# Performance work log

Measured on AMD Instinct MI355X. Metric: run time of the kernel, lower is better.

Reference implementation:

```python
"""One inference step of a 4-layer interleaved hybrid diffusion / flow-matching trunk.

Layer i uses token mixer (i mod 4): 0 differential attention, 1 windowed GQA with sink,
2 axial-rotary GQA, 3 bidirectional HGRN2. Every layer is followed by a SwiGLU FFN. Every
sub-layer is pre-RMSNorm + adaLN (shift/scale/gate from SiLU(cond) through a per-layer linear
map). Context tokens use the learned constant c_ctx as cond and read only context tokens.
Latent tokens use c and read all context keys (from the cache) plus their latent keys.

Inputs: x_prompt (BATCH, SEQ, D_MODEL) context tokens of new requests; x_sample
(DEC_BATCH, DEC_SEQ, D_MODEL) noisy latent grid tokens; c (DEC_BATCH, D_MODEL); cached context
tensors for PAST_LEN context tokens (leading dim DEC_BATCH, second dim = layers of that mixer):
  cache_a_k (DEC_BATCH, N_LAYERS_A, PAST_LEN, 2*A_HEADS, HEAD_DIM)
  cache_a_v (DEC_BATCH, N_LAYERS_A, PAST_LEN, A_HEADS, A_VDIM)
  cache_b_k / cache_b_v (DEC_BATCH, N_LAYERS_B, PAST_LEN, GQA_KV_HEADS, HEAD_DIM)
  cache_c_k / cache_c_v (DEC_BATCH, N_LAYERS_C, PAST_LEN, GQA_KV_HEADS, HEAD_DIM)
  state_d (DEC_BATCH, N_LAYERS_D, 2, D_HEADS, D_KDIM, D_VDIM)  final context scan states (fwd, bwd)
then c_ctx (D_MODEL,) and the weights.

Returns (y_prompt, y_sample, new_a_k, new_a_v, new_b_k, new_b_v, new_c_k, new_c_v, new_state_d):
  y_prompt (BATCH, SEQ, D_MODEL), y_sample (DEC_BATCH, DEC_SEQ, D_MODEL), and the context tensors
  of group (i) in the cache layouts above with leading dim BATCH and SEQ in place of PAST_LEN.
"""
import math
import jax
import jax.numpy as jnp
from jax import lax

D_MODEL = 1024
BATCH = 32
SEQ = 256
DEPTH = 4
DEC_BATCH = 4
DEC_SEQ = 2048
PAST_LEN = 512

GRID_W = 64
N_MIXERS = 4
HEAD_DIM = 64
ROPE_THETA = 10000.0
Q_BLOCK = 128
WINDOW = 128
EPS = 1e-6
NEG_INF = -1e30
A_HEADS = D_MODEL // (2 * HEAD_DIM)
A_VDIM = 2 * HEAD_DIM
GQA_HEADS = D_MODEL // HEAD_DIM
GQA_KV_HEADS = GQA_HEADS // 4
GQA_GROUP = GQA_HEADS // GQA_KV_HEADS
D_KDIM = 128
D_HEADS = D_MODEL // D_KDIM
D_VDIM = D_MODEL // D_HEADS
D_FDIM = D_HEADS * D_KDIM
CHUNK = 64
D_FF = -(-8 * D_MODEL // (3 * 256)) * 256
N_LAYERS_A = (DEPTH + 3) // 4
N_LAYERS_B = (DEPTH + 2) // 4
N_LAYERS_C = (DEPTH + 1) // 4
N_LAYERS_D = DEPTH // 4


def rms_norm(x, gain):
    xf = x.astype(jnp.float32)
    y = xf * lax.rsqrt(jnp.mean(xf * xf, axis=-1, keepdims=True) + EPS)
    return (y * gain.astype(jnp.float32)).astype(x.dtype)


def modulate(h, shift, scale):
    return h * (1 + scale[:, None]) + shift[:, None]


def axial_rope_tables(n_tokens):
    rows = n_tokens // GRID_W
    row = jnp.repeat(jnp.arange(rows, dtype=jnp.float32), GRID_W)
    col = jnp.tile(jnp.arange(GRID_W, dtype=jnp.float32), rows)
    axis_dim = HEAD_DIM // 2
    inv_freq = ROPE_THETA ** (-jnp.arange(0, axis_dim, 2, dtype=jnp.float32) / axis_dim)
    ang = jnp.stack([row[:, None] * inv_freq, col[:, None] * inv_freq], axis=1)
    return jnp.cos(ang), jnp.sin(ang)


def apply_rope(x, cos, sin):
    b, t, h, dh = x.shape
    xr = x.reshape(b, t, h, 2, 2, dh // 4)
    x1, x2 = xr[..., 0, :], xr[..., 1, :]
    cs = cos[None, :, None].astype(x.dtype)
    sn = sin[None, :, None].astype(x.dtype)
    out = jnp.stack([x1 * cs - x2 * sn, x2 * cs + x1 * sn], axis=-2)
    return out.reshape(b, t, h, dh)


def sweep_query_blocks(fn, q):
    b, t = q.shape[:2]
    nb = t // Q_BLOCK
    qb = jnp.moveaxis(q.reshape((b, nb, Q_BLOCK) + q.shape[2:]), 1, 0)
    out = lax.map(lambda a: fn(a[0], a[1]), (qb, jnp.arange(nb)))
    return jnp.moveaxis(out, 0, 1).reshape((b, t) + out.shape[3:])


def gqa_scores(qb, k):
    return jnp.einsum('bqgrd,bsgd->bgrqs', qb, k).astype(jnp.float32) * (HEAD_DIM ** -0.5)


def gqa_values(p, v):
    return jnp.einsum('bgrqs,bsgd->bqgrd', p.astype(v.dtype), v)


def softmax_with_sink(s, sink):
    sk = jnp.broadcast_to(sink[None, :, :, None, None], s.shape[:-1] + (1,))
    return jax.nn.softmax(jnp.concatenate([sk, s], axis=-1), axis=-1)[..., 1:]


def dense_gqa(q, k, v, sink):
    def block(qb, _):
        s = gqa_scores(qb, k)
        p = jax.nn.softmax(s, axis=-1) if sink is None else softmax_with_sink(s, sink)
        return gqa_values(p, v)
    return sweep_query_blocks(block, q)


def project_gqa(h, w_qkv, q_gain, k_gain, rope):
    b, t, _ = h.shape
    q, k, v = jnp.split(h @ w_qkv, [GQA_HEADS * HEAD_DIM, (GQA_HEADS + GQA_KV_HEADS) * HEAD_DIM], axis=-1)
    q = rms_norm(q.reshape(b, t, GQA_HEADS, HEAD_DIM), q_gain)
    k = rms_norm(k.reshape(b, t, GQA_KV_HEADS, HEAD_DIM), k_gain)
    v = v.reshape(b, t, GQA_KV_HEADS, HEAD_DIM)
    if rope is not None:
        q = apply_rope(q, *rope)
        k = apply_rope(k, *rope)
    return q.reshape(b, t, GQA_KV_HEADS, GQA_GROUP, HEAD_DIM), k, v


def mixer_diff_attn(h, w_qkv, w_o, q_gain, k_gain, sub_gain, lam, lam_init, rope, ctx_k, ctx_v):
    b, t, _ = h.shape
    q, k, v = jnp.split(h @ w_qkv, [D_MODEL, 2 * D_MODEL], axis=-1)
    q = rms_norm(q.reshape(b, t, 2 * A_HEADS, HEAD_DIM), q_gain)
    k = rms_norm(k.reshape(b, t, 2 * A_HEADS, HEAD_DIM), k_gain)
    v = v.reshape(b, t, A_HEADS, A_VDIM)
    if rope is not None:
        q = apply_rope(q, *rope)
        k = apply_rope(k, *rope)
    keys, vals = (k, v) if ctx_k is None else (jnp.concatenate([ctx_k, k], axis=1), jnp.concatenate([ctx_v, v], axis=1))
    keys = keys.reshape(b, keys.shape[1], A_HEADS, 2, HEAD_DIM)
    qh = q.reshape(b, t, A_HEADS, 2, HEAD_DIM)

    def block(qb, _):
        s = jnp.einsum('bqhmd,bkhmd->bhmqk', qb, keys).astype(jnp.float32) * (HEAD_DIM ** -0.5)
        p = jax.nn.softmax(s, axis=-1)
        a = p[:, :, 0] - lam * p[:, :, 1]
        return jnp.einsum('bhqk,bkhe->bqhe', a.astype(vals.dtype), vals)

    o = sweep_query_blocks(block, qh)
    o = rms_norm(o, sub_gain) * (1.0 - lam_init)
    return o.reshape(b, t, D_MODEL) @ w_o, k, v


def mixer_window_sink(h, w_qkv, w_o, q_gain, k_gain, sink, rope, ctx_k, ctx_v):
    b, t, _ = h.shape
    q, k, v = project_gqa(h, w_qkv, q_gain, k_gain, rope)
    sink = sink.astype(jnp.float32).reshape(GQA_KV_HEADS, GQA_GROUP)
    if ctx_k is None:
        o = dense_gqa(q, k, v, sink)
    else:
        n_ctx = ctx_k.shape[1]
        pad = ((0, 0), (Q_BLOCK, Q_BLOCK), (0, 0), (0, 0))
        kp, vp = jnp.pad(k, pad), jnp.pad(v, pad)
        offs = jnp.arange(3 * Q_BLOCK) - Q_BLOCK
        qi = jnp.arange(Q_BLOCK)

        def block(qb, j):
            kb = lax.dynamic_slice_in_dim(kp, j * Q_BLOCK, 3 * Q_BLOCK, axis=1)
            vb = lax.dynamic_slice_in_dim(vp, j * Q_BLOCK, 3 * Q_BLOCK, axis=1)
            qpos = j * Q_BLOCK + qi
            kpos = j * Q_BLOCK + offs
            valid = (jnp.abs(qpos[:, None] - kpos[None, :]) <= WINDOW) & ((kpos >= 0) & (kpos < t))[None, :]
            s_band = jnp.where(valid, gqa_scores(qb, kb), NEG_INF)
            s_ctx = gqa_scores(qb, ctx_k)
            p = softmax_with_sink(jnp.concatenate([s_ctx, s_band], axis=-1), sink)
            return gqa_values(p[..., :n_ctx], ctx_v) + gqa_values(p[..., n_ctx:], vb)

        o = sweep_query_blocks(block, q)
    return o.reshape(b, t, D_MODEL) @ w_o, k, v


def mixer_axial_gqa(h, w_qkv, w_o, q_gain, k_gain, rope, ctx_k, ctx_v):
    b, t, _ = h.shape
    q, k, v = project_gqa(h, w_qkv, q_gain, k_gain, rope)
    keys, vals = (k, v) if ctx_k is None else (jnp.concatenate([ctx_k, k], axis=1), jnp.concatenate([ctx_v, v], axis=1))
    o = dense_gqa(q, keys, vals, None)
    return o.reshape(b, t, D_MODEL) @ w_o, k, v


def chunk_gla(q, k, v, log_f, s0):
    b, t, h, dk = q.shape
    n = t // CHUNK
    rs = lambda a: a.reshape(b, n, CHUNK, h, a.shape[-1]).astype(jnp.float32)
    q, k, v, log_f = rs(q), rs(k), rs(v), rs(log_f)
    cum = jnp.cumsum(log_f, axis=2)
    last = cum[:, :, -1:]
    q_dec = q * jnp.exp(cum)
    k_in = k * jnp.exp(-cum)
    k_out = k * jnp.exp(last - cum)
    mask = jnp.tril(jnp.ones((CHUNK, CHUNK), jnp.float32))
    att = jnp.einsum('bnchk,bnshk->bnhcs', q_dec, k_in) * mask
    o_intra = jnp.einsum('bnhcs,bnshv->bnchv', att, v)
    d_state = jnp.einsum('bnshk,bnshv->bnhkv', k_out, v)
    decay = jnp.exp(last[:, :, 0])

    def step(s, inp):
        dec, ds = inp
        return dec[..., None] * s + ds, s

    s_final, s_prev = lax.scan(step, s0.astype(jnp.float32), (jnp.moveaxis(decay, 1, 0), jnp.moveaxis(d_state, 1, 0)))
    s_prev = jnp.moveaxis(s_prev, 0, 1)
    o_inter = jnp.einsum('bnchk,bnhkv->bnchv', q_dec, s_prev)
    return (o_intra + o_inter).reshape(b, t, h, v.shape[-1]), s_final


def mixer_hgrn2(h, w_in, w_o, g_gain, lb, s0):
    b, t, _ = h.shape
    q, f_fwd, f_bwd, i, g = jnp.split(h @ w_in, [D_FDIM, 2 * D_FDIM, 3 * D_FDIM, 3 * D_FDIM + D_MODEL], axis=-1)
    q = jax.nn.silu(q).reshape(b, t, D_HEADS, D_KDIM)
    v = i.reshape(b, t, D_HEADS, D_VDIM)
    outs, finals = [], []
    for d, f_logit in enumerate((f_fwd, f_bwd)):
        lbd = lb[d].astype(jnp.float32)
        f = lbd + (1.0 - lbd) * jax.nn.sigmoid(f_logit.astype(jnp.float32))
        k = (1.0 - f).reshape(b, t, D_HEADS, D_KDIM)
        log_f = jnp.log(f).reshape(b, t, D_HEADS, D_KDIM)
        qd, vd = q, v
        if d == 1:
            qd, k, vd, log_f = (jnp.flip(a, axis=1) for a in (qd, k, vd, log_f))
        o, s_fin = chunk_gla(qd, k, vd, log_f, s0[:, d])
        if d == 1:
            o = jnp.flip(o, axis=1)
        outs.append(o)
        finals.append(s_fin)
    o = (outs[0] + outs[1]).astype(h.dtype)
    o = rms_norm(o, g_gain) * jax.nn.silu(g.reshape(b, t, D_HEADS, D_VDIM))
    return o.reshape(b, t, D_MODEL) @ w_o, jnp.stack(finals, axis=1)


def swiglu(h, w_gate, w_up, w_down):
    return (jax.nn.silu(h @ w_gate) * (h @ w_up)) @ w_down


def setup_inputs(seed: int = 0) -> dict:
    key = jax.random.key(seed)
    ks = iter(jax.random.split(key, 48))

    def normal(shape, scale):
        return jax.random.normal(next(ks), shape, jnp.float32) * scale

    def gain(shape):
        return 1.0 + normal(shape, 0.05)

    D = D_MODEL
    gqa_in = (GQA_HEADS + 2 * GQA_KV_HEADS) * HEAD_DIM
    return {
        'x_prompt': normal((BATCH, SEQ, D), 1.0),
        'x_sample': normal((DEC_BATCH, DEC_SEQ, D), 1.0),
        'c': normal((DEC_BATCH, D), 1.0),
        'cache_a_k': normal((DEC_BATCH, N_LAYERS_A, PAST_LEN, 2 * A_HEADS, HEAD_DIM), 1.0),
        'cache_a_v': normal((DEC_BATCH, N_LAYERS_A, PAST_LEN, A_HEADS, A_VDIM), 1.0),
        'cache_b_k': normal((DEC_BATCH, N_LAYERS_B, PAST_LEN, GQA_KV_HEADS, HEAD_DIM), 1.0),
        'cache_b_v': normal((DEC_BATCH, N_LAYERS_B, PAST_LEN, GQA_KV_HEADS, HEAD_DIM), 1.0),
        'cache_c_k': normal((DEC_BATCH, N_LAYERS_C, PAST_LEN, GQA_KV_HEADS, HEAD_DIM), 1.0),
        'cache_c_v': normal((DEC_BATCH, N_LAYERS_C, PAST_LEN, GQA_KV_HEADS, HEAD_DIM), 1.0),
        'state_d': normal((DEC_BATCH, N_LAYERS_D, 2, D_HEADS, D_KDIM, D_VDIM), 0.3),
        'c_ctx': normal((D,), 1.0),
        'norm_mix': gain((DEPTH, D)),
        'norm_ffn': gain((DEPTH, D)),
        'w_ada': normal((DEPTH, D, 6 * D), 0.5 * D ** -0.5),
        'b_ada': normal((DEPTH, 6 * D), 0.01),
        'w_ffn_gate': normal((DEPTH, D, D_FF), D ** -0.5),
        'w_ffn_up': normal((DEPTH, D, D_FF), D ** -0.5),
        'w_ffn_down': normal((DEPTH, D_FF, D), D_FF ** -0.5),
        'w_qkv_a': normal((N_LAYERS_A, D, 3 * D), D ** -0.5),
        'w_o_a': normal((N_LAYERS_A, D, D), D ** -0.5),
        'qn_a': gain((N_LAYERS_A, HEAD_DIM)),
        'kn_a': gain((N_LAYERS_A, HEAD_DIM)),
        'subln_a': gain((N_LAYERS_A, A_VDIM)),
        'lam_q1_a': normal((N_LAYERS_A, HEAD_DIM), 0.1),
        'lam_k1_a': normal((N_LAYERS_A, HEAD_DIM), 0.1),
        'lam_q2_a': normal((N_LAYERS_A, HEAD_DIM), 0.1),
        'lam_k2_a': normal((N_LAYERS_A, HEAD_DIM), 0.1),
        'w_qkv_b': normal((N_LAYERS_B, D, gqa_in), D ** -0.5),
        'w_o_b': normal((N_LAYERS_B, D, D), D ** -0.5),
        'qn_b': gain((N_LAYERS_B, HEAD_DIM)),
        'kn_b': gain((N_LAYERS_B, HEAD_DIM)),
        'sink_b': normal((N_LAYERS_B, GQA_HEADS), 0.5),
        'w_qkv_c': normal((N_LAYERS_C, D, gqa_in), D ** -0.5),
        'w_o_c': normal((N_LAYERS_C, D, D), D ** -0.5),
        'qn_c': gain((N_LAYERS_C, HEAD_DIM)),
        'kn_c': gain((N_LAYERS_C, HEAD_DIM)),
        'w_in_d': normal((N_LAYERS_D, D, 3 * D_FDIM + 2 * D), D ** -0.5),
        'w_o_d': normal((N_LAYERS_D, D, D), D ** -0.5),
        'gn_d': gain((N_LAYERS_D, D_VDIM)),
        'lb_logits_d': normal((2, DEPTH, D_FDIM), 0.5),
    }


def reference(x_prompt, x_sample, c, cache_a_k, cache_a_v, cache_b_k, cache_b_v, cache_c_k, cache_c_v,
              state_d, c_ctx, norm_mix, norm_ffn, w_ada, b_ada, w_ffn_gate, w_ffn_up, w_ffn_down,
              w_qkv_a, w_o_a, qn_a, kn_a, subln_a, lam_q1_a, lam_k1_a, lam_q2_a, lam_k2_a,
              w_qkv_b, w_o_b, qn_b, kn_b, sink_b, w_qkv_c, w_o_c, qn_c, kn_c,
              w_in_d, w_o_d, gn_d, lb_logits_d):
    rope = axial_rope_tables(x_sample.shape[1])
    cond_ctx = jax.nn.silu(c_ctx)[None]
    cond_lat = jax.nn.silu(c)
    p_lb = jax.nn.softmax(lb_logits_d.astype(jnp.float32), axis=1)
    lb_all = jnp.cumsum(p_lb, axis=1) - p_lb[:, :1]
    zero_state = jnp.zeros((x_prompt.shape[0], 2, D_HEADS, D_KDIM, D_VDIM), jnp.float32)

    xp, xs = x_prompt, x_sample
    new_a_k, new_a_v, new_b_k, new_b_v, new_c_k, new_c_v, new_d = [], [], [], [], [], [], []
    for li in range(DEPTH):
        kind, j = li % N_MIXERS, li // N_MIXERS
        mod_p = jnp.split(cond_ctx @ w_ada[li] + b_ada[li], 6, axis=-1)
        mod_s = jnp.split(cond_lat @ w_ada[li] + b_ada[li], 6, axis=-1)
        hp = modulate(rms_norm(xp, norm_mix[li]), mod_p[0], mod_p[1])
        hs = modulate(rms_norm(xs, norm_mix[li]), mod_s[0], mod_s[1])
        if kind == 0:
            lam_init = 0.8 - 0.6 * math.exp(-0.3 * li)
            lam = (jnp.exp(jnp.sum(lam_q1_a[j] * lam_k1_a[j])) - jnp.exp(jnp.sum(lam_q2_a[j] * lam_k2_a[j]))
                   + lam_init).astype(jnp.float32)
            op, kc, vc = mixer_diff_attn(hp, w_qkv_a[j], w_o_a[j], qn_a[j], kn_a[j], subln_a[j], lam, lam_init,
                                         None, None, None)
            os_, _, _ = mixer_diff_attn(hs, w_qkv_a[j], w_o_a[j], qn_a[j], kn_a[j], subln_a[j], lam, lam_init,
                                        rope, cache_a_k[:, j], cache_a_v[:, j])
            new_a_k.append(kc)
            new_a_v.append(vc)
        elif kind == 1:
            op, kc, vc = mixer_window_sink(hp, w_qkv_b[j], w_o_b[j], qn_b[j], kn_b[j], sink_b[j], None, None, None)
            os_, _, _ = mixer_window_sink(hs, w_qkv_b[j], w_o_b[j], qn_b[j], kn_b[j], sink_b[j],
                                          rope, cache_b_k[:, j], cache_b_v[:, j])
            new_b_k.append(kc)
            new_b_v.append(vc)
        elif kind == 2:
            op, kc, vc = mixer_axial_gqa(hp, w_qkv_c[j], w_o_c[j], qn_c[j], kn_c[j], None, None, None)
            os_, _, _ = mixer_axial_gqa(hs, w_qkv_c[j], w_o_c[j], qn_c[j], kn_c[j],
                                        rope, cache_c_k[:, j], cache_c_v[:, j])
            new_c_k.append(kc)
            new_c_v.append(vc)
        else:
            op, sc = mixer_hgrn2(hp, w_in_d[j], w_o_d[j], gn_d[j], lb_all[:, li], zero_state)
            os_, _ = mixer_hgrn2(hs, w_in_d[j], w_o_d[j], gn_d[j], lb_all[:, li], state_d[:, j])
            new_d.append(sc)
        xp = xp + mod_p[2][:, None] * op
        xs = xs + mod_s[2][:, None] * os_
        hp = modulate(rms_norm(xp, norm_ffn[li]), mod_p[3], mod_p[4])
        hs = modulate(rms_norm(xs, norm_ffn[li]), mod_s[3], mod_s[4])
        xp = xp + mod_p[5][:, None] * swiglu(hp, w_ffn_gate[li], w_ffn_up[li], w_ffn_down[li])
        xs = xs + mod_s[5][:, None] * swiglu(hs, w_ffn_gate[li], w_ffn_up[li], w_ffn_down[li])

    return (xp, xs, jnp.stack(new_a_k, axis=1), jnp.stack(new_a_v, axis=1), jnp.stack(new_b_k, axis=1),
            jnp.stack(new_b_v, axis=1), jnp.stack(new_c_k, axis=1), jnp.stack(new_c_v, axis=1),
            jnp.stack(new_d, axis=1))
```

## Files before the change

kernel.hip:

```cpp
#include <hip/hip_runtime.h>
#include <hip/hip_cooperative_groups.h>
#include <cstdio>
#include <cstdint>
namespace cg = cooperative_groups;
#define N_LAUNCH_MODE 1
namespace pg8 {
#define PG8_LAS __attribute__((address_space(3)))
typedef unsigned short bf16_t;
typedef short bf16x8 __attribute__((ext_vector_type(8)));
typedef float f32x4 __attribute__((ext_vector_type(4)));
typedef unsigned u32x4 __attribute__((ext_vector_type(4)));
constexpr int BM = 256, BK = 64, HALF = 128, HTB = HALF * BK * 2  , STAGE_BYTES = 8 * HTB, NXCD = 8, WGM = 8;

__host__ __device__ __forceinline__ int lds_byte(int r, int c) { const int st = (r >> 4) * 2 + (c >> 5), rr = r & 15, cc = c & 31, ob = rr * 64 + cc * 2; return st * 1024 + (ob ^ (((ob >> 9) & 1) << 5)); }
__host__ __device__ __forceinline__ void stage_rc(int b, int& R, int& C) { const int st = b / 1024, sb = b % 1024, swz = sb ^ (((sb >> 9) & 1) << 5); R = (st >> 1) * 16 + swz / 64; C = (st & 1) * 32 + (swz % 64) / 2; }
__host__ __device__ __forceinline__ int perm32(int rho) { const int n = rho >> 4, i = rho & 15; return 8 * (i >> 2) + 4 * n + (i & 3); }

struct Unit { int pm, pn, idx; };
struct Gemm { const bf16_t* A; const bf16_t* Bt; int M, N, K; };

struct StaticOrder {
    int nM, nN, nwg, G, c;
    __host__ __device__ void init(int M, int N, int G_, int c_) { nM = M / BM; nN = N / BM; nwg = nM * nN; G = G_; c = c_; }
    __host__ __device__ bool next(int i, Unit& u) const {
        const long L = (long)i * G + c; if (L >= nwg) return false;
        int wgid = (int)L; { const int q = nwg / NXCD, r = nwg % NXCD, xcd = wgid % NXCD, off = wgid / NXCD; wgid = (xcd < r ? xcd * (q + 1) : r * (q + 1) + (xcd - r) * q) + off; }
        const int nig = WGM * nN, gid = wgid / nig, fm = gid * WGM, gsz = (nM - fm) < WGM ? (nM - fm) : WGM;
        u.pm = fm + ((wgid % nig) % gsz); u.pn = (wgid % nig) / gsz; u.idx = i; return true;
    }
    __device__ __forceinline__ void a_ready(const Unit&) const {}
    __device__ __forceinline__ void done(const Unit&) const {}
};
template <class Epi, class Sched, bool ALIGN_EPI = false, bool SP2 = false, int KROT = 0>
__device__ __forceinline__ void gemm_phase(PG8_LAS unsigned char* lds, const Gemm g, const Sched& S, const Epi& E, int wid_s) {
    unsigned msk_o = ~0u; asm volatile("" : "+s"(msk_o)); int tid_l = (int)__builtin_amdgcn_mbcnt_hi(msk_o, __builtin_amdgcn_mbcnt_lo(msk_o, 0u)); tid_l += wid_s * 64;
    int wid_o = wid_s; asm volatile("" : "+s"(wid_o));
    const int tid = tid_l, wid = wid_o, lane = tid & 63, wr = wid >> 2, wc = wid & 3, fr = lane & 15, fq = lane >> 4;
    const int K = g.K, nt = K / BK;
    unsigned voffA[2], voffB[2];
#pragma unroll
    for (int i = 0; i < 2; ++i) { int R, C; stage_rc(tid * 16 + i * 8192, R, C); const int Rb = Epi::PERM ? ((R & ~31) + perm32(R & 31)) : R;
        voffA[i] = (unsigned)(R * K + C) * 2u; voffB[i] = (unsigned)(Rb * K + C) * 2u; }
    const size_t kstep = (size_t)(BK * 2);
    const size_t hstep = (size_t)HALF * K * 2;
    const size_t tstep = 2 * hstep;
    const unsigned ldsw = (unsigned)wid * 1024u;
    const int aoff = lds_byte(wr * 64 + fr, fq * 8), boff = lds_byte(wc * 32 + fr, fq * 8);
#define PG8_SA(b, h) (((b) * 2 + (h)) * HTB)
#define PG8_SB(b, h) ((4 + (b) * 2 + (h)) * HTB)
#define PG8_STAGE(bufoff, gbase, voff) do { _Pragma("unroll") for (int _i = 0; _i < 2; ++_i) \
        __builtin_amdgcn_global_load_lds((const unsigned*)((const char*)(gbase) + (voff)[_i]), (PG8_LAS unsigned*)(lds + (bufoff) + ldsw + _i * 8192), 16, 0, 0); } while (0)
#define PG8_LDA(dst, b, h) do { _Pragma("unroll") for (int m = 0; m < 4; ++m) _Pragma("unroll") for (int k = 0; k < 2; ++k) dst[m][k] = *(const PG8_LAS bf16x8*)(lds + PG8_SA(b, h) + aoff + m * 2048 + k * 1024); } while (0)
#define PG8_LDB(dst, b, h) do { _Pragma("unroll") for (int n = 0; n < 2; ++n) _Pragma("unroll") for (int k = 0; k < 2; ++k) dst[n][k] = *(const PG8_LAS bf16x8*)(lds + PG8_SB(b, h) + boff + n * 2048 + k * 1024); } while (0)
#define PG8_MMA(ai, bj, At, Bt) do { __builtin_amdgcn_s_setprio(1); _Pragma("unroll") for (int m = 0; m < 4; ++m) _Pragma("unroll") for (int n = 0; n < 2; ++n) _Pragma("unroll") for (int k = 0; k < 2; ++k) \
        acc[ai][bj][m][n] = __builtin_amdgcn_mfma_f32_16x16x32_bf16(Bt[n][k], At[m][k], acc[ai][bj][m][n], 0, 0, 0); __builtin_amdgcn_s_setprio(0); } while (0)
#define PG8_WAIT_V(n) asm volatile("s_waitcnt vmcnt(" #n ")" ::: "memory")
#define PG8_WAIT_L(n) asm volatile("s_waitcnt lgkmcnt(" #n ")" ::: "memory")
#define PG8_BAR __builtin_amdgcn_s_barrier()
#define PG8_SCHED __builtin_amdgcn_sched_barrier(0)
    Unit cur, nxt; int ui = 0;
    if (!S.next(0, cur)) return;
    f32x4 acc[2][2][4][2];
#pragma unroll
    for (int a = 0; a < 2; ++a)
#pragma unroll
        for (int b = 0; b < 2; ++b)
#pragma unroll
            for (int m = 0; m < 4; ++m)
#pragma unroll
                for (int n = 0; n < 2; ++n) acc[a][b][m][n] = (f32x4){0.f, 0.f, 0.f, 0.f};
    bf16x8 At[4][2], B0[2][2], B1[2][2];
    const char* cA = (const char*)g.A + (size_t)cur.pm * tstep; const char* cB = (const char*)g.Bt + (size_t)cur.pn * tstep;
    if constexpr (KROT != 0) { cA += (size_t)KROT * kstep; cB += (size_t)KROT * kstep; }
    S.a_ready(cur);
    if constexpr (SP2) {
        PG8_STAGE(PG8_SB(0, 0), cB, voffB); PG8_STAGE(PG8_SB(0, 1), cB + hstep, voffB); PG8_STAGE(PG8_SA(0, 0), cA, voffA); PG8_STAGE(PG8_SA(0, 1), cA + hstep, voffA);
        if (wr == 1) PG8_BAR;
        PG8_WAIT_V(2); PG8_BAR;
        PG8_STAGE(PG8_SB(1, 0), cB + kstep, voffB); PG8_STAGE(PG8_SA(1, 0), cA + kstep, voffA); PG8_STAGE(PG8_SB(1, 1), cB + hstep + kstep, voffB);
        PG8_WAIT_V(6); PG8_BAR;
    } else {
        PG8_STAGE(PG8_SB(0, 0), cB, voffB); PG8_STAGE(PG8_SA(0, 0), cA, voffA); PG8_STAGE(PG8_SB(0, 1), cB + hstep, voffB); PG8_STAGE(PG8_SA(0, 1), cA + hstep, voffA);
        if (wr == 1) PG8_BAR;
        PG8_WAIT_V(4); PG8_BAR;
        PG8_STAGE(PG8_SB(1, 0), cB + kstep, voffB); PG8_STAGE(PG8_SA(1, 0), cA + kstep, voffA); PG8_STAGE(PG8_SB(1, 1), cB + hstep + kstep, voffB);
        PG8_WAIT_V(6); PG8_BAR;
    }
    for (;;) {
        const bool has_next = S.next(ui + 1, nxt);
        const char* nA = has_next ? (const char*)g.A + (size_t)nxt.pm * tstep : cA; const char* nB = has_next ? (const char*)g.Bt + (size_t)nxt.pn * tstep : cB;
        for (int t = 0; t < nt; t += 2) {
            const bool last = (t == nt - 2);
            const char* a1 = cA + (size_t)(t + 1) * kstep;
            if constexpr (KROT != 0) { if (t + 2 + KROT == nt) { cA -= (size_t)nt * kstep; cB -= (size_t)nt * kstep; } }
            const char* a2 = last ? nA : cA + (size_t)(t + 2) * kstep; const char* b2 = last ? nB : cB + (size_t)(t + 2) * kstep;
            const char* a3 = a2 + kstep; const char* b3 = b2 + kstep;
            if (last && has_next) S.a_ready(nxt);
            if constexpr (SP2) {
            PG8_LDB(B0, 0, 0); PG8_LDB(B1, 0, 1); PG8_SCHED; PG8_LDA(At, 0, 0); PG8_STAGE(PG8_SA(1, 1), a1 + hstep, voffA);
            PG8_WAIT_V(8); PG8_WAIT_L(0); PG8_BAR; PG8_MMA(0, 0, At, B0); PG8_MMA(0, 1, At, B1); PG8_BAR; PG8_SCHED;
            PG8_LDA(At, 0, 1); PG8_STAGE(PG8_SB(0, 0), b2, voffB); PG8_STAGE(PG8_SB(0, 1), b2 + hstep, voffB); PG8_STAGE(PG8_SA(0, 0), a2, voffA);
            PG8_WAIT_V(8); PG8_WAIT_L(0); PG8_BAR; PG8_MMA(1, 0, At, B0); PG8_MMA(1, 1, At, B1); PG8_BAR; PG8_SCHED;
            PG8_LDB(B0, 1, 0); PG8_LDB(B1, 1, 1); PG8_SCHED; PG8_LDA(At, 1, 0); PG8_STAGE(PG8_SA(0, 1), a2 + hstep, voffA);
            PG8_WAIT_V(8); PG8_WAIT_L(0); PG8_BAR; PG8_MMA(0, 0, At, B0); PG8_MMA(0, 1, At, B1); PG8_BAR; PG8_SCHED;
            PG8_LDA(At, 1, 1); PG8_STAGE(PG8_SB(1, 0), b3, voffB); PG8_STAGE(PG8_SB(1, 1), b3 + hstep, voffB); PG8_STAGE(PG8_SA(1, 0), a3, voffA);
            PG8_WAIT_V(8); PG8_WAIT_L(0); PG8_BAR; PG8_MMA(1, 0, At, B0); PG8_MMA(1, 1, At, B1); PG8_BAR; PG8_SCHED;
            } else {
            PG8_LDB(B0, 0, 0); PG8_SCHED; PG8_LDA(At, 0, 0); PG8_STAGE(PG8_SA(1, 1), a1 + hstep, voffA);
            PG8_WAIT_L(8); PG8_BAR; PG8_WAIT_L(0); PG8_MMA(0, 0, At, B0); PG8_BAR; PG8_SCHED;
            PG8_LDB(B1, 0, 1); PG8_STAGE(PG8_SB(0, 0), b2, voffB);
            PG8_BAR; PG8_WAIT_L(0); PG8_MMA(0, 1, At, B1); PG8_BAR;
            PG8_LDA(At, 0, 1); PG8_STAGE(PG8_SA(0, 0), a2, voffA);
            PG8_BAR; PG8_WAIT_L(0); PG8_MMA(1, 0, At, B0); PG8_BAR; PG8_SCHED;
            PG8_STAGE(PG8_SB(0, 1), b2 + hstep, voffB);
            PG8_WAIT_V(6); PG8_BAR; PG8_MMA(1, 1, At, B1); PG8_BAR;
            PG8_LDB(B0, 1, 0); PG8_SCHED; PG8_LDA(At, 1, 0); PG8_STAGE(PG8_SA(0, 1), a2 + hstep, voffA);
            PG8_WAIT_L(8); PG8_BAR; PG8_WAIT_L(0); PG8_MMA(0, 0, At, B0); PG8_BAR; PG8_SCHED;
            PG8_LDB(B1, 1, 1); PG8_STAGE(PG8_SB(1, 0), b3, voffB);
            PG8_BAR; PG8_WAIT_L(0); PG8_MMA(0, 1, At, B1); PG8_BAR;
            PG8_LDA(At, 1, 1); PG8_STAGE(PG8_SA(1, 0), a3, voffA);
            PG8_BAR; PG8_WAIT_L(0); PG8_MMA(1, 0, At, B0); PG8_BAR; PG8_SCHED;
            PG8_STAGE(PG8_SB(1, 1), b3 + hstep, voffB);
            PG8_WAIT_V(6); PG8_BAR; PG8_MMA(1, 1, At, B1); PG8_BAR;
            }
        }
        if constexpr (ALIGN_EPI) { if (wr == 0) PG8_BAR; }
        if constexpr (!Epi::AFTER_DRAIN) { E(acc, cur, wr, wc, fr, fq); S.done(cur); }
        if (!has_next) break;
#pragma unroll
        for (int a = 0; a < 2; ++a)
#pragma unroll
            for (int b = 0; b < 2; ++b)
#pragma unroll
                for (int m = 0; m < 4; ++m)
#pragma unroll
                    for (int n = 0; n < 2; ++n) acc[a][b][m][n] = (f32x4){0.f, 0.f, 0.f, 0.f};
        cur = nxt; cA = nA; cB = nB; ++ui;
        if constexpr (ALIGN_EPI) { if (wr == 1) PG8_BAR; }
    }
    PG8_WAIT_V(0);
    if constexpr (!ALIGN_EPI) { if (wr == 0) PG8_BAR; }
    PG8_BAR;
    if constexpr (Epi::AFTER_DRAIN) { E.fused(acc, cur, wr, wc, fr, fq, lds, wid, lane); S.done(cur); }
#undef PG8_SA
#undef PG8_SB
#undef PG8_STAGE
#undef PG8_LDA
#undef PG8_LDB
#undef PG8_MMA
#undef PG8_WAIT_V
#undef PG8_WAIT_L
#undef PG8_BAR
#undef PG8_SCHED
}
}
#define LAS __attribute__((address_space(3)))
typedef unsigned short bf16_t;
typedef float f32x4 __attribute__((ext_vector_type(4)));
typedef float f32x2 __attribute__((ext_vector_type(2)));
typedef float f32x16 __attribute__((ext_vector_type(16)));
typedef short bf16x8 __attribute__((ext_vector_type(8)));
typedef unsigned u32x4 __attribute__((ext_vector_type(4)));
typedef unsigned u32x2 __attribute__((ext_vector_type(2)));
typedef LAS unsigned char* ldsp_t;

constexpr int D = 1024, MROWS = 16384, MP = 8192, DFF = 2816;
constexpr float EPS = 1e-6f;
constexpr float C2 = 0.125f * 1.4426950408889634f;
constexpr float LOG2E = 1.4426950408889634f;

constexpr size_t OUT_X = 0, OUT_AK = 16777216, OUT_AV = 25165824, OUT_BK = 33554432, OUT_BV = 35651584, OUT_CK = 37748736, OUT_CV = 39845888, OUT_SD = 41943040;

constexpr size_t MiB = 1u << 20;
constexpr size_t WS_MODP = 150 * MiB + 192 * MiB;
constexpr size_t WS_TAB = 5 * MiB;
constexpr size_t WS_BIAS = WS_TAB + 512 * 1024;
constexpr size_t WS_ROPE = WS_BIAS + 1 * MiB;
constexpr size_t WS_SMALL = WS_ROPE + 16 * 1024;
constexpr size_t WS_RSS = 7 * MiB;
constexpr size_t WS_W = 10 * MiB;
constexpr size_t W_FF1 = WS_W;
constexpr size_t W_FF2 = W_FF1 + 44 * MiB;
constexpr size_t W_QKVA = W_FF2 + 22 * MiB;
constexpr size_t W_O = W_QKVA + 6 * MiB;
constexpr size_t W_QKVB = W_O + 8 * MiB;
constexpr size_t W_QKVC = W_QKVB + 3 * MiB;
constexpr size_t W_IND = W_QKVC + 3 * MiB;
constexpr size_t WS_CTX = 106 * MiB;
constexpr size_t CTX_KA = WS_CTX, CTX_VA = WS_CTX + 4 * MiB, CTX_KB = WS_CTX + 8 * MiB, CTX_VB = WS_CTX + 9 * MiB, CTX_KC = WS_CTX + 10 * MiB, CTX_VC = WS_CTX + 11 * MiB;
constexpr size_t WS_XS = 118 * MiB;
constexpr size_t WS_BIG = 150 * MiB;
constexpr size_t WS_XB = 342 * MiB;
constexpr size_t WS_END = 374 * MiB;
constexpr size_t B_Q = WS_BIG, B_K = WS_BIG + 32 * MiB, B_V = WS_BIG + 64 * MiB, B_O = WS_BIG + 96 * MiB;
constexpr size_t B_H = WS_BIG;
constexpr size_t B_DQ = WS_BIG, B_DV = WS_BIG + 32 * MiB, B_DG = WS_BIG + 64 * MiB, B_DLF = WS_BIG + 96 * MiB  , B_DOB = WS_BIG + 160 * MiB;

constexpr int SV_QNA = 0, SV_KNA = 64, SV_SUBLN = 128, SV_QNB = 256, SV_KNB = 320, SV_SINK = 384, SV_QNC = 448, SV_KNC = 512, SV_GND = 576, SV_LAM = 704, SV_OSC = 705, SV_LB = 1024;
constexpr int LDS_BYTES = 147456;
constexpr int NTHREADS = 512;

struct Params {
    const float* in[40];
    float* out;
    unsigned char* ws;
    int ph_lo, ph_hi;
};

typedef __bf16 bf16x2_t __attribute__((ext_vector_type(2)));
__device__ __forceinline__ unsigned cvt_pk(float lo, float hi) { const f32x2 v = {lo, hi}; const bf16x2_t b = __builtin_convertvector(v, bf16x2_t); return __builtin_bit_cast(unsigned, b); }
__device__ __forceinline__ unsigned short f2bf(float f) { return (unsigned short)(cvt_pk(f, 0.f) & 0xffffu); }
__device__ __forceinline__ float bf2f(unsigned short b) { return __builtin_bit_cast(float, (unsigned)b << 16); }
__device__ __forceinline__ float fast_exp(float x) { return __builtin_amdgcn_exp2f(x * LOG2E); }
__device__ __forceinline__ float silu_f(float x) { return x * __builtin_amdgcn_rcpf(1.f + fast_exp(-x)); }
__device__ __forceinline__ float sigmoid_f(float x) { return __builtin_amdgcn_rcpf(1.f + fast_exp(-x)); }
__device__ __forceinline__ float max3f(float a, float b, float c) { float r; asm("v_max3_f32 %0, %1, %2, %3" : "=v"(r) : "v"(a), "v"(b), "v"(c)); return r; }
__device__ __forceinline__ int crow(int r, int hi) { return (r & 3) + 8 * (r >> 2) + 4 * hi; }
__device__ __forceinline__ int grp_of_pm(int pm) { return pm < 32 ? 0 : 1 + ((pm - 32) >> 3); }
__device__ __forceinline__ float rstd_of(const float* rss, int row) { const f32x4 s = *(const f32x4*)(rss + (size_t)row * 4); return rsqrtf(((s.x + s.y) + (s.z + s.w)) * (1.f / 1024.f) + EPS); }
__device__ __forceinline__ float lane_xor16(float v) { const auto r = __builtin_amdgcn_permlane16_swap(__float_as_uint(v), __float_as_uint(v), false, false); const int l = __builtin_amdgcn_mbcnt_hi(~0u, __builtin_amdgcn_mbcnt_lo(~0u, 0u)); return __uint_as_float((l & 16) ? r[0] : r[1]); }
__device__ __forceinline__ float lane_xor32(float v) { const auto r = __builtin_amdgcn_permlane32_swap(__float_as_uint(v), __float_as_uint(v), false, false); const int l = __builtin_amdgcn_mbcnt_hi(~0u, __builtin_amdgcn_mbcnt_lo(~0u, 0u)); return __uint_as_float((l & 32) ? r[0] : r[1]); }
__device__ __forceinline__ float wave_sum(float v) {
    v += __uint_as_float((unsigned)__builtin_amdgcn_mov_dpp((int)__float_as_uint(v), 0xB1, 0xF, 0xF, true));
    v += __uint_as_float((unsigned)__builtin_amdgcn_mov_dpp((int)__float_as_uint(v), 0x4E, 0xF, 0xF, true));
    v += __uint_as_float((unsigned)__builtin_amdgcn_mov_dpp((int)__float_as_uint(v), 0x141, 0xF, 0xF, true));
    v += __uint_as_float((unsigned)__builtin_amdgcn_mov_dpp((int)__float_as_uint(v), 0x140, 0xF, 0xF, true));
    v += lane_xor16(v);
    v += lane_xor32(v);
    return v;
}
#define WG_BARRIER() __syncthreads()
__device__ __forceinline__ int fresh_tid(int wid_s) { unsigned m = ~0u; asm volatile("" : "+s"(m)); const int l = (int)__builtin_amdgcn_mbcnt_hi(m, __builtin_amdgcn_mbcnt_lo(m, 0u)); return wid_s * 64 + l; }
#define FRESH_TID(w) fresh_tid(w)
#define LAUNDER_S(p) asm volatile("" : "+s"(p))
#define OPAQUE_PTR(T, name, src) size_t name##_z = 0; LAUNDER_S(name##_z); T name = (src) + name##_z

using pg8::Unit;

__device__ __forceinline__ unsigned dpp_xor1(unsigned v) { return (unsigned)__builtin_amdgcn_mov_dpp((int)v, 0xB1, 0xF, 0xF, true); }
__device__ __forceinline__ unsigned dpp_xor2(unsigned v) { return (unsigned)__builtin_amdgcn_mov_dpp((int)v, 0x4E, 0xF, 0xF, true); }
template <int LAYER> struct EpiQKV {
    static constexpr bool PERM = true, AFTER_DRAIN = false;
    unsigned char* ws_; float* out_; int li;
    __device__ __forceinline__ void operator()(const f32x4 (&acc)[2][2][4][2], const Unit& u, int wr, int wc, int fr_, int fq_) const {
        int fr = fr_, fq = fq_; asm volatile("" : "+v"(fr), "+v"(fq));
        constexpr int NKT = (LAYER == 0) ? 4 : 1, KH = (LAYER == 0) ? 16 : 4, VH = (LAYER == 0) ? 8 : 4, DV = (LAYER == 0) ? 128 : 64;
        const int pn = u.pn, kind = pn < 4 ? 0 : (pn < 4 + NKT ? 1 : 2);
        const int g = grp_of_pm(u.pm); const bool sample = u.pm >= 32;
        OPAQUE_PTR(unsigned char*, ws, ws_); OPAQUE_PTR(float*, outp, out_);
        const float* rss = (const float*)(ws + WS_RSS) + (size_t)(2 * li) * MROWS * 4;
        const float* bias = (const float*)(ws + WS_BIAS) + (size_t)(2 * li) * 5 * 5632; constexpr int nstride = 5632;
        const float* sv = (const float*)(ws + WS_SMALL);
        const float* qg = sv + (li == 0 ? SV_QNA : (li == 1 ? SV_QNB : SV_QNC)); const float* kg = qg + 64;
        bf16_t* Q = (bf16_t*)(ws + B_Q); bf16_t* Kp = (bf16_t*)(ws + B_K); bf16_t* Ks = (bf16_t*)(ws + B_K + 16 * MiB); bf16_t* Vtp = (bf16_t*)(ws + B_V); bf16_t* Vts = (bf16_t*)(ws + B_V + 16 * MiB);
        float* outK = outp + (li == 0 ? OUT_AK : (li == 1 ? OUT_BK : OUT_CK)); float* outV = outp + (li == 0 ? OUT_AV : (li == 1 ? OUT_BV : OUT_CV));
        float rsv[2][4];
#pragma unroll
        for (int ai = 0; ai < 2; ++ai)
#pragma unroll
            for (int m = 0; m < 4; ++m) rsv[ai][m] = rstd_of(rss, u.pm * 256 + ai * 128 + wr * 64 + m * 16 + fr);
        float ifr[2][4];
#pragma unroll
        for (int n = 0; n < 2; ++n)
#pragma unroll
            for (int e = 0; e < 4; ++e) ifr[n][e] = __builtin_amdgcn_exp2f(-(float)(8 * (fq & 1) + 4 * n + e) * (13.287712379549449f / 16.f)) * 0.15915494309189535f;
        const float sgn = (fq & 2) ? 1.f : -1.f;
        f32x4 bv[2][2], gv[2][2];
#pragma unroll
        for (int bj = 0; bj < 2; ++bj)
#pragma unroll
            for (int n = 0; n < 2; ++n) {
                bv[bj][n] = *(const f32x4*)(bias + (size_t)g * nstride + pn * 256 + bj * 128 + wc * 32 + 8 * fq + 4 * n);
                gv[bj][n] = (kind < 2) ? *(const f32x4*)((kind == 0 ? qg : kg) + 32 * bj + 8 * fq + 4 * n) : (f32x4){1.f, 1.f, 1.f, 1.f};
            }
#pragma unroll
        for (int ai = 0; ai < 2; ++ai)
#pragma unroll
            for (int m = 0; m < 4; ++m) {
                const int row = u.pm * 256 + ai * 128 + wr * 64 + m * 16 + fr;
                const float rs = rsv[ai][m];
                const int b = sample ? ((row - MP) >> 11) : (row >> 8), t = sample ? ((row - MP) & 2047) : (row & 255);
                const int T = sample ? 2048 : 256;
                f32x4 v[2][2];
#pragma unroll
                for (int bj = 0; bj < 2; ++bj)
#pragma unroll
                    for (int n = 0; n < 2; ++n) v[bj][n] = acc[ai][bj][m][n] * rs + bv[bj][n];
                if (kind < 2) {
                    float ss = 0.f;
#pragma unroll
                    for (int bj = 0; bj < 2; ++bj)
#pragma unroll
                        for (int n = 0; n < 2; ++n) { const f32x4 x = v[bj][n]; ss += (x.x * x.x + x.y * x.y) + (x.z * x.z + x.w * x.w); }
                    ss += lane_xor16(ss); ss += lane_xor32(ss);
                    const float r = rsqrtf(ss * (1.f / 64.f) + EPS);
#pragma unroll
                    for (int bj = 0; bj < 2; ++bj)
#pragma unroll
                        for (int n = 0; n < 2; ++n) v[bj][n] = v[bj][n] * r * gv[bj][n];
                    if (sample) {
#pragma unroll
                        for (int bj = 0; bj < 2; ++bj) {
                            const float idx = (float)(bj ? (t & 63) : (t >> 6));
#pragma unroll
                            for (int n = 0; n < 2; ++n)
#pragma unroll
                                for (int e = 0; e < 4; ++e) {
                                    const float mine = v[bj][n][e];
                                    const auto sw = __builtin_amdgcn_permlane32_swap(__float_as_uint(mine), __float_as_uint(mine), false, false);
                                    const float other = __uint_as_float(fq & 2 ? sw[0] : sw[1]);
                                    const float rev = idx * ifr[n][e];
                                    v[bj][n][e] = mine * __builtin_amdgcn_cosf(rev) + sgn * other * __builtin_amdgcn_sinf(rev);
                                }
                        }
                    }
                    if (kind == 0) {
                        bf16_t* dst = Q + (size_t)row * 1024 + (pn * 4 + wc) * 64 + 8 * fq;
#pragma unroll
                        for (int bj = 0; bj < 2; ++bj) { const f32x4 x = v[bj][0] * C2, y = v[bj][1] * C2; u32x4 w; w.x = cvt_pk(x.x, x.y); w.y = cvt_pk(x.z, x.w); w.z = cvt_pk(y.x, y.y); w.w = cvt_pk(y.z, y.w); *(u32x4*)(dst + 32 * bj) = w; }
                    } else {
                        const int kh = (pn - 4) * 4 + wc;
                        bf16_t* dst = (sample ? Ks : Kp) + ((size_t)(b * KH + kh) * T + t) * 64 + 8 * fq;
#pragma unroll
                        for (int bj = 0; bj < 2; ++bj) { const f32x4 x = v[bj][0], y = v[bj][1]; u32x4 w; w.x = cvt_pk(x.x, x.y); w.y = cvt_pk(x.z, x.w); w.z = cvt_pk(y.x, y.y); w.w = cvt_pk(y.z, y.w); *(u32x4*)(dst + 32 * bj) = w;
                            if (!sample) { float* o = outK + (size_t)row * (KH * 64) + kh * 64 + 32 * bj + 8 * fq; *(f32x4*)o = x; *(f32x4*)(o + 4) = y; } }
                    }
                } else {
#pragma unroll
                    for (int bj = 0; bj < 2; ++bj) {
                        const int lcol = (pn - 4 - NKT) * 256 + 64 * wc + 32 * bj + 8 * fq;
                        const int vh = lcol / DV, d0 = lcol % DV;
                        const f32x4 x = v[bj][0], y = v[bj][1];
                        if (!sample) { float* o = outV + (size_t)row * (VH * DV) + lcol; *(f32x4*)o = x; *(f32x4*)(o + 4) = y; }
                        unsigned p0 = cvt_pk(x.x, x.y), p1 = cvt_pk(x.z, x.w), p2 = cvt_pk(y.x, y.y), p3 = cvt_pk(y.z, y.w);
                        const bool odd = fr & 1, hi2 = fr & 2;
                        const unsigned r0 = dpp_xor1(odd ? p0 : p1), r1 = dpp_xor1(odd ? p2 : p3);
                        const unsigned a0 = odd ? r0 : p0, a1 = odd ? p1 : r0, a2 = odd ? r1 : p2, a3 = odd ? p3 : r1;
                        const unsigned q0 = dpp_xor2(hi2 ? a0 : a2), q1 = dpp_xor2(hi2 ? a1 : a3);
                        const unsigned f0 = hi2 ? q0 : a0, f1 = hi2 ? q1 : a1, f2 = hi2 ? a2 : q0, f3 = hi2 ? a3 : q1;
                        u32x2 wlo, whi;
                        wlo.x = (f0 & 0xffffu) | (f1 << 16); wlo.y = (f2 & 0xffffu) | (f3 << 16); whi.x = (f0 >> 16) | (f1 & 0xffff0000u); whi.y = (f2 >> 16) | (f3 & 0xffff0000u);
                        bf16_t* dst = (sample ? Vts : Vtp) + ((size_t)(b * VH + vh) * DV + d0 + 2 * (fr & 3)) * T + (t & ~3);
                        *(u32x2*)dst = wlo; *(u32x2*)(dst + T) = whi;
                    }
                }
            }
    }
};

struct EpiInD {
    static constexpr bool PERM = true, AFTER_DRAIN = false;
    unsigned char* ws_;
    __device__ __forceinline__ void operator()(const f32x4 (&acc)[2][2][4][2], const Unit& u, int wr, int wc, int fr_, int fq_) const {
        int fr = fr_, fq = fq_; asm volatile("" : "+v"(fr), "+v"(fq));
        const int pn = u.pn, kind = pn >> 2;
        const int grp = grp_of_pm(u.pm);
        OPAQUE_PTR(unsigned char*, ws, ws_);
        const float* rss = (const float*)(ws + WS_RSS) + (size_t)6 * MROWS * 4;
        const float* bias = (const float*)(ws + WS_BIAS) + (size_t)6 * 5 * 5632; constexpr int nstride = 5632;
        const float* lbv = (const float*)(ws + WS_SMALL) + SV_LB;
        bf16_t* q = (bf16_t*)(ws + B_DQ); bf16_t* v = (bf16_t*)(ws + B_DV); bf16_t* g = (bf16_t*)(ws + B_DG); _Float16* lf = (_Float16*)(ws + B_DLF);
        float rs[2][4];
#pragma unroll
        for (int ai = 0; ai < 2; ++ai)
#pragma unroll
            for (int m = 0; m < 4; ++m) rs[ai][m] = rstd_of(rss, u.pm * 256 + ai * 128 + wr * 64 + m * 16 + fr);
        f32x4 bva[2][2], lba[2][2];
#pragma unroll
        for (int bj = 0; bj < 2; ++bj)
#pragma unroll
            for (int n = 0; n < 2; ++n) {
                bva[bj][n] = *(const f32x4*)(bias + (size_t)grp * nstride + pn * 256 + bj * 128 + wc * 32 + 8 * fq + 4 * n);
                lba[bj][n] = (kind == 1 || kind == 2) ? *(const f32x4*)(lbv + (kind - 1) * 1024 + (pn & 3) * 256 + 64 * wc + 32 * bj + 8 * fq + 4 * n) : (f32x4){0.f, 0.f, 0.f, 0.f};
            }
#pragma unroll
        for (int bj = 0; bj < 2; ++bj) {
            const int lcol = (pn & 3) * 256 + 64 * wc + 32 * bj + 8 * fq;
#pragma unroll
            for (int ai = 0; ai < 2; ++ai)
#pragma unroll
                for (int m = 0; m < 4; ++m) {
                    const int row = u.pm * 256 + ai * 128 + wr * 64 + m * 16 + fr;
                    f32x4 x = acc[ai][bj][m][0] * rs[ai][m] + bva[bj][0], y = acc[ai][bj][m][1] * rs[ai][m] + bva[bj][1];
                    if (kind == 1 || kind == 2) {
                        typedef _Float16 h8 __attribute__((ext_vector_type(8)));
                        h8 o;
#pragma unroll
                        for (int e = 0; e < 4; ++e) { const float l0 = lba[bj][0][e], l1 = lba[bj][1][e];
                            o[e] = (_Float16)__builtin_amdgcn_logf(l0 + (1.f - l0) * sigmoid_f(x[e]));
                            o[4 + e] = (_Float16)__builtin_amdgcn_logf(l1 + (1.f - l1) * sigmoid_f(y[e])); }
                        *(h8*)(lf + (size_t)row * 2048 + (kind - 1) * 1024 + lcol) = o;
                    } else {
                        if (kind == 0) { x.x = silu_f(x.x); x.y = silu_f(x.y); x.z = silu_f(x.z); x.w = silu_f(x.w); y.x = silu_f(y.x); y.y = silu_f(y.y); y.z = silu_f(y.z); y.w = silu_f(y.w); }
                        bf16_t* dst = (kind == 0 ? q : (kind == 3 ? v : g)) + (size_t)row * 1024 + lcol;
                        u32x4 w; w.x = cvt_pk(x.x, x.y); w.y = cvt_pk(x.z, x.w); w.z = cvt_pk(y.x, y.y); w.w = cvt_pk(y.z, y.w); *(u32x4*)dst = w;
                    }
                }
        }
    }
};

constexpr int EPI_LDS = 131072, EPI_SLOT = 2048, EPI_MAXU = 6;
__device__ __forceinline__ void stage_epi_rb(ldsp_t lds, const pg8::StaticOrder& S, const float* rss, const float* bias, int nstride, int wid_s) {
    const int tid = FRESH_TID(wid_s);
    for (int i = 0; i < EPI_MAXU; ++i) {
        Unit u; if (!S.next(i, u)) break;
        LAS float* sp = (LAS float*)(lds + EPI_LDS + i * EPI_SLOT);
        if (tid < 256) sp[tid] = rstd_of(rss, u.pm * 256 + tid);
        else sp[tid] = bias[(size_t)grp_of_pm(u.pm) * nstride + u.pn * 256 + (tid - 256)];
    }
    WG_BARRIER();
}

struct EpiSwiGLU {
    static constexpr bool PERM = true, AFTER_DRAIN = false;
    unsigned char* ws_; int li; ldsp_t lds_;
    __device__ __forceinline__ void operator()(const f32x4 (&acc)[2][2][4][2], const Unit& u, int wr, int wc, int fr_, int fq_) const {
        int fr = fr_, fq = fq_; asm volatile("" : "+v"(fr), "+v"(fq));
        const int pn = u.pn;
        OPAQUE_PTR(unsigned char*, ws, ws_);
        const LAS float* sp = (const LAS float*)(lds_ + EPI_LDS + u.idx * EPI_SLOT);
        bf16_t* H = (bf16_t*)(ws + B_H);
        float rs[2][4];
#pragma unroll
        for (int ai = 0; ai < 2; ++ai)
#pragma unroll
            for (int m = 0; m < 4; ++m) rs[ai][m] = sp[ai * 128 + wr * 64 + m * 16 + fr];
        f32x4 bga[2], bua[2];
#pragma unroll
        for (int n = 0; n < 2; ++n) { const LAS float* bp = sp + 256 + wc * 32 + 8 * fq + 4 * n; bga[n] = *(const LAS f32x4*)(bp); bua[n] = *(const LAS f32x4*)(bp + 128); }
#pragma unroll
        for (int ai = 0; ai < 2; ++ai)
#pragma unroll
            for (int m = 0; m < 4; ++m) {
                const int row = u.pm * 256 + ai * 128 + wr * 64 + m * 16 + fr;
                u32x4 w;
#pragma unroll
                for (int n = 0; n < 2; ++n) {
                    const f32x4 gt = acc[ai][0][m][n] * rs[ai][m] + bga[n], up = acc[ai][1][m][n] * rs[ai][m] + bua[n];
                    const float h0 = silu_f(gt.x) * up.x, h1 = silu_f(gt.y) * up.y, h2 = silu_f(gt.z) * up.z, h3 = silu_f(gt.w) * up.w;
                    if (n == 0) { w.x = cvt_pk(h0, h1); w.y = cvt_pk(h2, h3); } else { w.z = cvt_pk(h0, h1); w.w = cvt_pk(h2, h3); }
                }
                *(u32x4*)(H + (size_t)row * DFF + pn * 128 + wc * 32 + 8 * fq) = w;
            }
    }
};

struct EpiRes {
    static constexpr bool PERM = true, AFTER_DRAIN = true;
    const float* xin_p; const float* xin_s; unsigned char* ws_; float* out_; int li; int ffn;
    __device__ __forceinline__ void fused(f32x4 (&acc)[2][2][4][2], const Unit& u, int wr, int wc, int fr_, int fq_, PG8_LAS unsigned char* lds, int wid, int lane) const {
        int fr = fr_, fq = fq_; asm volatile("" : "+v"(fr), "+v"(fq));
        const int pn = u.pn, grp = grp_of_pm(u.pm);
        OPAQUE_PTR(unsigned char*, ws, ws_); OPAQUE_PTR(float*, X, out_);
        const float* TAB = (const float*)(ws + WS_TAB);
        const float* gate = TAB + (size_t)li * 5 * 4096 + (ffn ? 3072 : 1024);
        const float* cs = ffn ? (li < 3 ? TAB + (size_t)(li + 1) * 5 * 4096 : (const float*)nullptr) : TAB + (size_t)li * 5 * 4096 + 2048;
        bf16_t* xs = (bf16_t*)(ws + WS_XS);
        float* rss_out = (float*)(ws + WS_RSS) + (size_t)(ffn ? (li < 3 ? 2 * li + 2 : 7) : 2 * li + 1) * MROWS * 4;
        LAS float* P = (LAS float*)lds;
        const bool src_f32 = (li == 0 && !ffn), dst_f32 = (li == 3 && ffn);
        const float* xbase = (u.pm < 32) ? (xin_p + (size_t)(u.pm * 256) * 1024) : (xin_s + (size_t)(u.pm * 256 - MP) * 1024);
        bf16_t* xb = (bf16_t*)(ws + WS_XB) + (size_t)(u.pm * 256) * 1024;
        float* xo = X + (size_t)(u.pm * 256) * 1024;
        float ss[2][4];
#pragma unroll
        for (int ai = 0; ai < 2; ++ai)
#pragma unroll
            for (int m = 0; m < 4; ++m) ss[ai][m] = 0.f;
#pragma unroll
        for (int bj = 0; bj < 2; ++bj) {
            asm volatile("" ::: "memory");
            const int col = pn * 256 + bj * 128 + wc * 32 + 8 * fq;
            const f32x4 g0 = *(const f32x4*)(gate + (size_t)grp * 4096 + col), g1 = *(const f32x4*)(gate + (size_t)grp * 4096 + col + 4);
            const f32x4 c0 = cs ? *(const f32x4*)(cs + (size_t)grp * 4096 + col) : (f32x4){0.f, 0.f, 0.f, 0.f}, c1 = cs ? *(const f32x4*)(cs + (size_t)grp * 4096 + col + 4) : (f32x4){0.f, 0.f, 0.f, 0.f};
#pragma unroll
            for (int ai = 0; ai < 2; ++ai)
#pragma unroll
                for (int m = 0; m < 4; ++m) {
                    const int rl = ai * 128 + wr * 64 + m * 16 + fr;
                    f32x4 x0, x1;
                    if (src_f32) { x0 = *(const f32x4*)(xbase + (size_t)rl * 1024 + col); x1 = *(const f32x4*)(xbase + (size_t)rl * 1024 + col + 4); }
                    else { const u32x4 w = *(const u32x4*)(xb + (size_t)rl * 1024 + col);
                        x0 = (f32x4){bf2f(w.x & 0xffff), bf2f(w.x >> 16), bf2f(w.y & 0xffff), bf2f(w.y >> 16)}; x1 = (f32x4){bf2f(w.z & 0xffff), bf2f(w.z >> 16), bf2f(w.w & 0xffff), bf2f(w.w >> 16)}; }
                    const f32x4 n0 = x0 + g0 * acc[ai][bj][m][0], n1 = x1 + g1 * acc[ai][bj][m][1];
                    { if (dst_f32) { *(f32x4*)(xo + (size_t)rl * 1024 + col) = n0; *(f32x4*)(xo + (size_t)rl * 1024 + col + 4) = n1; }
                                else { u32x4 w; w.x = cvt_pk(n0.x, n0.y); w.y = cvt_pk(n0.z, n0.w); w.z = cvt_pk(n1.x, n1.y); w.w = cvt_pk(n1.z, n1.w); *(u32x4*)(xb + (size_t)rl * 1024 + col) = w; } }
                    if (cs) {
                        ss[ai][m] += ((n0.x * n0.x + n0.y * n0.y) + (n0.z * n0.z + n0.w * n0.w)) + ((n1.x * n1.x + n1.y * n1.y) + (n1.z * n1.z + n1.w * n1.w));
                        const f32x4 y0 = n0 * c0, y1 = n1 * c1; u32x4 w; w.x = cvt_pk(y0.x, y0.y); w.y = cvt_pk(y0.z, y0.w); w.z = cvt_pk(y1.x, y1.y); w.w = cvt_pk(y1.z, y1.w);
                        *(u32x4*)(xs + (size_t)(u.pm * 256 + rl) * 1024 + col) = w;
                    }
                }
        }
        if (cs) {
#pragma unroll
            for (int ai = 0; ai < 2; ++ai)
#pragma unroll
                for (int m = 0; m < 4; ++m) { float t = ss[ai][m]; t += lane_xor16(t); t += lane_xor32(t); if (fq == 0) P[(ai * 128 + wr * 64 + m * 16 + fr) * 4 + wc] = t; }
            WG_BARRIER();
            const int tid = wid * 64 + lane;
            if (tid < 256) { const f32x4 p = *(const LAS f32x4*)(P + tid * 4); rss_out[(size_t)(u.pm * 256 + tid) * 4 + pn] = (p.x + p.y) + (p.z + p.w); }
            WG_BARRIER();
        }
    }
};

struct AttnArgs {
    const bf16_t* Q; const bf16_t* Kp; const bf16_t* Ks; const bf16_t* Vtp; const bf16_t* Vts; const bf16_t* cK; const bf16_t* cVt; bf16_t* O;
    const float* sink; int window; float lam; float osc; const float* subln;
};

#define AT_MFMA(a, b, c) __builtin_amdgcn_mfma_f32_32x32x16_bf16(a, b, c, 0, 0, 0)
#define AT_PIN(x) asm volatile("" : "+v"(x))
#define AT_SB() __builtin_amdgcn_sched_barrier(0)
template <int MODE>
__device__ __forceinline__ void attn_unit_rs(ldsp_t lds, const AttnArgs& A, int stream, int b, int hd, int qb, int wid_s) {
    constexpr int DV = MODE == 0 ? 128 : 64, KH = MODE == 0 ? 16 : 4, VH = MODE == 0 ? 8 : 4, NS = MODE == 0 ? 2 : 1, NDB = DV / 32, NPV = 4 * NDB, VPRE = MODE == 0 ? 4 : 8;
    constexpr int NSLOT = MODE == 1 ? 6 : 3, AHEAD = MODE == 1 ? 2 : 1;
    constexpr bool NIC = MODE == 1;
    constexpr int NVL = DV / 64, KBYTES = 64 * 144, VBYTES = DV * 144, STAGE = NS * KBYTES + VBYTES;
    int wid_o = wid_s; asm volatile("" : "+s"(wid_o));
    const int tid = FRESH_TID(wid_s), lane = tid & 63, wid = wid_o, l31 = lane & 31, hi = lane >> 5;
    const int T = stream ? 2048 : 256, base_row = stream ? MP + b * 2048 : b * 256;
    const int msub = MODE == 0 ? (wid & 1) : 0, rb = MODE == 0 ? (wid >> 1) : (wid >> 2);
    const int qhead = MODE == 0 ? 2 * hd + msub : 4 * hd + (wid & 3);
    const int qrow0 = qb * (MODE == 0 ? 128 : 64) + rb * 32;
    const int nctx = stream ? 8 : 0;
    int tlo = 0, thi = T / 64;
    if (A.window && stream) { tlo = qb - 2 < 0 ? 0 : qb - 2; thi = (qb + 2 > 31 ? 31 : qb + 2) + 1; }
    const int NT = nctx + (thi - tlo);
    const bf16_t* Kown = stream ? A.Ks : A.Kp; const bf16_t* Vown = stream ? A.Vts : A.Vtp;
    u32x4 kreg[NS], vreg[NVL];
    auto load_tile = [&](int j) {
        const bool isctx = j < nctx; const int tt = isctx ? j : tlo + (j - nctx); const int TT = isctx ? 512 : T;
        const bf16_t* kb = isctx ? A.cK : Kown; const bf16_t* vb = isctx ? A.cVt : Vown;
#pragma unroll
        for (int s = 0; s < NS; ++s) { const int kh = MODE == 0 ? 2 * hd + s : hd; kreg[s] = *(const u32x4*)(kb + ((size_t)(b * KH + kh) * TT + 64 * tt) * 64 + tid * 8); }
#pragma unroll
        for (int i = 0; i < NVL; ++i) { const int d = (tid >> 3) + 64 * i; vreg[i] = *(const u32x4*)(vb + ((size_t)(b * VH + hd) * DV + d) * TT + 64 * tt + (tid & 7) * 8); }
    };
    auto store_tile = [&](int boff) {
        ldsp_t base = lds + boff;
#pragma unroll
        for (int s = 0; s < NS; ++s) *(LAS u32x4*)(base + s * KBYTES + (tid >> 3) * 144 + (tid & 7) * 16) = kreg[s];
#pragma unroll
        for (int i = 0; i < NVL; ++i) { ldsp_t p = base + NS * KBYTES + ((tid >> 3) + 64 * i) * 144 + (tid & 6) * 16 + (tid & 1) * 8;
            *(LAS u32x2*)(p) = (u32x2){vreg[i].x, vreg[i].y}; *(LAS u32x2*)(p + 16) = (u32x2){vreg[i].z, vreg[i].w}; }
    };
    auto slot = [&](int t) { return (t % NSLOT) * STAGE; };
    load_tile(0);
    bf16x8 qf[4];
    {
        const bf16_t* qp = A.Q + (size_t)(base_row + qrow0 + l31) * 1024 + qhead * 64 + hi * 8;
#pragma unroll
        for (int ds = 0; ds < 4; ++ds) qf[ds] = *(const bf16x8*)(qp + ds * 16);
    }
    constexpr float THR = 4.f;
    float mrun, lrun; bool first;
    if (A.sink) { mrun = A.sink[qhead] * LOG2E; lrun = hi == 0 ? 1.f : 0.f; first = false; } else { mrun = 0.f; lrun = 0.f; first = true; }
    f32x16 negm;
#pragma unroll
    for (int r = 0; r < 16; ++r) negm[r] = -mrun;
    f32x16 o[NDB];
#pragma unroll
    for (int i = 0; i < NDB; ++i) o[i] = f32x16{};
    ldsp_t kp0 = lds + msub * KBYTES + l31 * 144 + hi * 16;
    ldsp_t vp0 = lds + NS * KBYTES + l31 * 144 + hi * 16;
    auto mask_tile = [&](f32x16& C0, f32x16& C1, int j) {
        if (A.window && stream && j >= nctx) {
            const int tt = tlo + (j - nctx), qpos = qrow0 + l31;
            if (tt == qb - 2) {
                int th = qpos - 128 - 64 * tt - 4 * hi; asm volatile("" : "+v"(th));
#pragma unroll
                for (int r = 0; r < 16; ++r) { const int cr = (r & 3) + 8 * (r >> 2); if (cr < th) C0[r] = -1e30f; if (cr + 32 < th) C1[r] = -1e30f; }
            } else if (tt == qb + 2) {
                int th = qpos + 128 - 64 * tt - 4 * hi; asm volatile("" : "+v"(th));
#pragma unroll
                for (int r = 0; r < 16; ++r) { const int cr = (r & 3) + 8 * (r >> 2); if (cr > th) C0[r] = -1e30f; if (cr + 32 > th) C1[r] = -1e30f; }
            }
        }
    };
    auto row_max = [&](f32x16& C0, f32x16& C1) {
        asm volatile("s_nop 15\n\ts_nop 7" : "+v"(C0), "+v"(C1));
        float a = max3f(C0[0], C0[1], C1[0]), bb = max3f(C0[2], C0[3], C1[1]); a = max3f(a, C1[2], C1[3]);
#pragma unroll
        for (int r = 4; r < 16; r += 4) { a = max3f(a, C0[r], C0[r + 1]); bb = max3f(bb, C0[r + 2], C0[r + 3]); a = max3f(a, C1[r], C1[r + 1]); bb = max3f(bb, C1[r + 2], C1[r + 3]); }
        float mx = max3f(a, bb, bb);
        const auto rr = __builtin_amdgcn_permlane32_swap(__float_as_uint(mx), __float_as_uint(mx), false, false);
        return fmaxf(__uint_as_float(rr[0]), __uint_as_float(rr[1]));
    };
    auto step_end = [&]() { asm volatile("s_waitcnt lgkmcnt(0)\n\ts_barrier" ::: "memory"); };
    f32x16 pA0, pA1, pB0, pB1;
    store_tile(slot(0)); if (NT > 1) load_tile(1);
    if (AHEAD == 2) { if (NT > 1) store_tile(slot(1)); if (NT > 2) load_tile(2); }
    step_end();
    {
        bf16x8 kf[8];
#pragma unroll
        for (int g = 0; g < 8; ++g) kf[g] = *(const LAS bf16x8*)(kp0 + (g & 1) * 4608 + (g >> 1) * 32);
#pragma unroll
        for (int ds = 0; ds < 4; ++ds) { pA0 = AT_MFMA(kf[2 * ds], qf[ds], ds == 0 ? (NIC ? negm : f32x16{}) : pA0); pA1 = AT_MFMA(kf[2 * ds + 1], qf[ds], ds == 0 ? (NIC ? negm : f32x16{}) : pA1); }
        mask_tile(pA0, pA1, 0);
        const float mx = NIC ? row_max(pA0, pA1) : row_max(pA0, pA1) - mrun;
        if (first || __any(mx > THR)) {
            const float dl = first ? mx : fmaxf(mx, 0.f);
            mrun += dl;
            if (NIC) {
#pragma unroll
                for (int r = 0; r < 16; ++r) { pA0[r] -= dl; pA1[r] -= dl; negm[r] = -mrun; }
            }
            lrun *= __builtin_amdgcn_exp2f(-dl);
        }
        { const float nm = NIC ? 0.f : -mrun;
#pragma unroll
        for (int r = 0; r < 16; ++r) { pA0[r] = __builtin_amdgcn_exp2f(NIC ? pA0[r] : pA0[r] + nm); pA1[r] = __builtin_amdgcn_exp2f(NIC ? pA1[r] : pA1[r] + nm); } }
        if (NT > AHEAD) store_tile(slot(AHEAD));
        if (NT > AHEAD + 1) load_tile(AHEAD + 1);
        step_end();
    }
    u32x4 pw[4]; bf16x8 vfr[NPV];
#define AT_VRD(i, vb_) do { const int k_ = (i) / NDB, db_ = (i) % NDB; vfr[i] = *(const LAS bf16x8*)((vb_) + db_ * 4608 + k_ * 32); } while (0)
#define AT_VF(i) vfr[i]
#define AT_PWF(k) __builtin_bit_cast(bf16x8, pw[k])
    auto step = [&](f32x16& C0, f32x16& C1, f32x16& P0, f32x16& P1, int j) __attribute__((always_inline)) {
        if (j + AHEAD < NT) store_tile(slot(j + AHEAD));
        if (j + AHEAD + 1 < NT) load_tile(j + AHEAD + 1);
        bf16x8 kf[8];
        ldsp_t kb_ = kp0 + slot(j); ldsp_t vb_ = vp0 + slot(j - 1);
        kf[0] = *(const LAS bf16x8*)(kb_); kf[1] = *(const LAS bf16x8*)(kb_ + 4608);
        AT_SB();
        float sacc = 0.f;
#define AT_GA(g, CN, P) do { if ((g) + 2 < 8) kf[((g) + 2) & 7] = *(const LAS bf16x8*)(kb_ + (((g) + 2) & 1) * 4608 + (((g) + 2) >> 1) * 32); if ((g) < VPRE) AT_VRD(((g) < VPRE ? (g) : 0), vb_); AT_SB(); \
        CN = AT_MFMA(kf[g], qf[(g) >> 1], (g) < 2 ? (NIC ? negm : f32x16{}) : CN); \
        sacc += P[4 * ((g) & 3)]; sacc += P[4 * ((g) & 3) + 1]; sacc += P[4 * ((g) & 3) + 2]; sacc += P[4 * ((g) & 3) + 3]; \
        pw[(g) >> 1][2 * ((g) & 1)] = cvt_pk(P[4 * ((g) & 3)], P[4 * ((g) & 3) + 1]); pw[(g) >> 1][2 * ((g) & 1) + 1] = cvt_pk(P[4 * ((g) & 3) + 2], P[4 * ((g) & 3) + 3]); \
        AT_PIN(pw[(g) >> 1]); AT_PIN(sacc); AT_SB(); } while (0)
        AT_GA(0, C0, P0); AT_GA(1, C1, P0); AT_GA(2, C0, P0); AT_GA(3, C1, P0); AT_GA(4, C0, P1); AT_GA(5, C1, P1); AT_GA(6, C0, P1); AT_GA(7, C1, P1);
        lrun += sacc;
        mask_tile(C0, C1, j);
        const float mx = NIC ? row_max(C0, C1) : row_max(C0, C1) - mrun;
        bool resc = false; float alpha = 1.f;
        if (__builtin_expect(__any(mx > THR), 0)) {
            const float dl = fmaxf(mx, 0.f);
            mrun += dl;
            if (NIC) {
#pragma unroll
                for (int r = 0; r < 16; ++r) { C0[r] -= dl; C1[r] -= dl; negm[r] = -mrun; }
            }
            alpha = __builtin_amdgcn_exp2f(-dl); lrun *= alpha; resc = true;
        }
        float nm = NIC ? 0.f : -mrun; AT_PIN(nm);
        AT_SB();
        constexpr int EPG = 32 / NPV;
#pragma unroll
        for (int i = 0; i < NPV; ++i) {
            if (i + VPRE < NPV) { AT_VRD((i + VPRE < NPV ? i + VPRE : 0), vb_); AT_SB(); }
            o[i % NDB] = AT_MFMA(AT_VF(i), AT_PWF(i / NDB), o[i % NDB]);
            f32x16& X = (i * EPG) < 16 ? C0 : C1;
#pragma unroll
            for (int e = 0; e < EPG; ++e) X[(i * EPG + e) & 15] = __builtin_amdgcn_exp2f(NIC ? X[(i * EPG + e) & 15] : X[(i * EPG + e) & 15] + nm);
            AT_PIN(X); AT_SB();
        }
        if (resc) {
#pragma unroll
            for (int d = 0; d < NDB; ++d)
#pragma unroll
                for (int r = 0; r < 16; ++r) o[d][r] *= alpha;
        }
        if (AHEAD == 1 || (j & 1) == 0) step_end();
    };
    auto drain = [&](f32x16& P0, f32x16& P1) __attribute__((always_inline)) {
        ldsp_t vb_ = vp0 + slot(NT - 1);
        float sacc = 0.f;
#pragma unroll
        for (int r = 0; r < 16; ++r) sacc += P0[r] + P1[r];
        lrun += sacc;
#pragma unroll
        for (int k = 0; k < 4; ++k) { const f32x16& P = k < 2 ? P0 : P1; const int s8 = 8 * (k & 1);
            pw[k] = (u32x4){cvt_pk(P[s8], P[s8 + 1]), cvt_pk(P[s8 + 2], P[s8 + 3]), cvt_pk(P[s8 + 4], P[s8 + 5]), cvt_pk(P[s8 + 6], P[s8 + 7])}; }
#pragma unroll
        for (int i = 0; i < NPV; ++i) { AT_VRD(i, vb_); o[i % NDB] = AT_MFMA(AT_VF(i), AT_PWF(i / NDB), o[i % NDB]); }
    };
    int j = 1;
    for (; j + 1 < NT; j += 2) { step(pB0, pB1, pA0, pA1, j); step(pA0, pA1, pB0, pB1, j + 1); }
    if (j < NT) { step(pB0, pB1, pA0, pA1, j); drain(pB0, pB1); } else drain(pA0, pA1);
    asm volatile("s_waitcnt lgkmcnt(0)\n\ts_barrier" ::: "memory");
#undef AT_VRD
#undef AT_VF
#undef AT_PWF
#undef AT_GA
    const float ltot = lrun + __shfl_xor(lrun, 32);
    const float inv = 1.f / ltot;
    bf16_t* orow = A.O + (size_t)(base_row + qrow0 + l31) * 1024;
    if (MODE == 1) {
        bf16_t* dst = orow + qhead * 64;
#pragma unroll
        for (int db = 0; db < NDB; ++db)
#pragma unroll
            for (int g4 = 0; g4 < 4; ++g4) { u32x2 w; w.x = cvt_pk(o[db][4 * g4] * inv, o[db][4 * g4 + 1] * inv); w.y = cvt_pk(o[db][4 * g4 + 2] * inv, o[db][4 * g4 + 3] * inv);
                *(u32x2*)(dst + 32 * db + 8 * g4 + 4 * hi) = w; }
    } else {
        LAS float* X = (LAS float*)lds + (size_t)rb * 4096;
        if (msub == 1) {
            const float sc = inv * A.lam;
#pragma unroll
            for (int db = 0; db < NDB; ++db)
#pragma unroll
                for (int r = 0; r < 16; ++r) X[(db * 16 + r) * 64 + lane] = o[db][r] * sc;
        }
        WG_BARRIER();
        if (msub == 0) {
            float ss = 0.f;
#pragma unroll
            for (int db = 0; db < NDB; ++db)
#pragma unroll
                for (int r = 0; r < 16; ++r) { const float v = o[db][r] * inv - X[(db * 16 + r) * 64 + lane]; o[db][r] = v; ss += v * v; }
            ss += lane_xor32(ss);
            const float rn = rsqrtf(ss * (1.f / 128.f) + EPS) * A.osc;
            bf16_t* dst = orow + hd * 128;
#pragma unroll
            for (int db = 0; db < NDB; ++db)
#pragma unroll
                for (int g4 = 0; g4 < 4; ++g4) { const int d0 = 32 * db + 8 * g4 + 4 * hi; const f32x4 sg = *(const f32x4*)(A.subln + d0);
                    u32x2 w; w.x = cvt_pk(o[db][4 * g4] * rn * sg.x, o[db][4 * g4 + 1] * rn * sg.y); w.y = cvt_pk(o[db][4 * g4 + 2] * rn * sg.z, o[db][4 * g4 + 3] * rn * sg.w);
                    *(u32x2*)(dst + d0) = w; }
        }
        WG_BARRIER();
    }
}

constexpr int G_QD = 0, G_KIN = 17408, G_KOT = 34816, G_VT = 52224, G_ATT = 60928, G_ST0 = 70144, G_ST1 = 87552, G_DEC = 104960, G_SEG = 105472  ;
struct GlaArgs { const bf16_t* q; const bf16_t* v; const _Float16* lf; bf16_t* o_f; bf16_t* o_b; const float* s0; float* sout; };

struct GlaRegs { _Float16 rl[16]; bf16_t rq[16]; u32x4 rv; };
__device__ __forceinline__ void gla_fetch(const GlaArgs& A, GlaRegs& R, int uc, int n, int tid) {
    const int sk = tid & 127, seg = tid >> 7, vt_t = tid >> 3, vt_ch = tid & 7;
    const int st_ = uc < 128 ? 1 : 0, v_ = st_ ? uc : uc - 128, b_ = v_ >> 5, h_ = (v_ >> 2) & 7, d_ = (v_ >> 1) & 1, vh_ = v_ & 1;
    const int nc_ = st_ ? 32 : 4, br_ = st_ ? MP + b_ * 2048 : b_ * 256;
    const int cidx = d_ ? nc_ - 1 - n : n; const int row0 = br_ + cidx * 64;
    const _Float16* lp = A.lf + (size_t)row0 * 2048 + d_ * 1024 + h_ * 128 + sk;
    const bf16_t* qp = A.q + (size_t)row0 * 1024 + h_ * 128 + sk;
#pragma unroll
    for (int i = 0; i < 16; ++i) { const int p = 16 * seg + i, t = d_ ? 63 - p : p; R.rl[i] = lp[(size_t)t * 2048]; R.rq[i] = qp[(size_t)t * 1024]; }
    R.rv = *(const u32x4*)(A.v + (size_t)(row0 + vt_t) * 1024 + h_ * 128 + vh_ * 64 + vt_ch * 8);
}
__device__ __forceinline__ void gla_unit(ldsp_t lds, const GlaArgs& A, int ucode, int unext, GlaRegs& R, int wid_s) {
    const int stream = ucode < 128 ? 1 : 0, uv = stream ? ucode : ucode - 128, b = uv >> 5, h = (uv >> 2) & 7, dir = (uv >> 1) & 1, vhalf = uv & 1;
    int wid_o = wid_s; asm volatile("" : "+s"(wid_o));
    const int tid = FRESH_TID(wid_s), lane = tid & 63, wid = wid_o, l31 = lane & 31, hi = lane >> 5;
    const int kb = wid & 3, vb = wid >> 2;
    const int T = stream ? 2048 : 256, NC = T / 64, base_row = stream ? MP + b * 2048 : b * 256;
    const int sk = tid & 127, seg = tid >> 7;
    const int vt_t = tid >> 3, vt_ch = tid & 7;
    f32x16 S = f32x16{};
    if (stream) {
        const float* sp = A.s0 + ((size_t)(b * 2 + dir) * 8 + h) * 16384;
#pragma unroll
        for (int r = 0; r < 16; ++r) S[r] = sp[(32 * kb + crow(r, hi)) * 128 + vhalf * 64 + 32 * vb + l31];
    }
    auto publish = [&](int which) {
        ldsp_t st = lds + (which ? G_ST1 : G_ST0) + (32 * vb + l31) * 272;
#pragma unroll
        for (int g4 = 0; g4 < 4; ++g4) { u32x2 w; w.x = cvt_pk(S[4 * g4], S[4 * g4 + 1]); w.y = cvt_pk(S[4 * g4 + 2], S[4 * g4 + 3]); *(LAS u32x2*)(st + (32 * kb + 8 * g4 + 4 * hi) * 2) = w; }
    };
    publish(0);
    int cur = 0;
    bf16_t* obuf = dir ? A.o_b : A.o_f;
    for (int n = 0; n < NC; ++n) {
        const int cidx = dir ? NC - 1 - n : n; const int row0 = base_row + cidx * 64;
        float c[16], kk[16]; float run = 1.f;
#pragma unroll
        for (int i = 0; i < 16; ++i) { const float f = __builtin_amdgcn_exp2f((float)R.rl[i]); kk[i] = 1.f - f; run *= f; c[i] = run; }
        *(LAS float*)(lds + G_SEG + (seg * 128 + sk) * 4) = run;
        {
            ldsp_t p = lds + G_VT + (vt_ch * 8) * 136 + vt_t * 2;
            *(LAS bf16_t*)(p) = (bf16_t)(R.rv.x & 0xffff); *(LAS bf16_t*)(p + 136) = (bf16_t)(R.rv.x >> 16);
            *(LAS bf16_t*)(p + 2 * 136) = (bf16_t)(R.rv.y & 0xffff); *(LAS bf16_t*)(p + 3 * 136) = (bf16_t)(R.rv.y >> 16);
            *(LAS bf16_t*)(p + 4 * 136) = (bf16_t)(R.rv.z & 0xffff); *(LAS bf16_t*)(p + 5 * 136) = (bf16_t)(R.rv.z >> 16);
            *(LAS bf16_t*)(p + 6 * 136) = (bf16_t)(R.rv.w & 0xffff); *(LAS bf16_t*)(p + 7 * 136) = (bf16_t)(R.rv.w >> 16);
        }
        WG_BARRIER();
        {
            const float s0 = *(const LAS float*)(lds + G_SEG + (0 * 128 + sk) * 4), s1 = *(const LAS float*)(lds + G_SEG + (1 * 128 + sk) * 4);
            const float s2 = *(const LAS float*)(lds + G_SEG + (2 * 128 + sk) * 4), s3 = *(const LAS float*)(lds + G_SEG + (3 * 128 + sk) * 4);
            const float tot = (s0 * s1) * (s2 * s3);
            const float pre = seg == 0 ? 1.f : (seg == 1 ? s0 : (seg == 2 ? s0 * s1 : s0 * s1 * s2));
            if (seg == 0) *(LAS float*)(lds + G_DEC + sk * 4) = tot;
            const f32x2 pre2 = {pre, pre}, tot2 = {tot, tot};
            unsigned ko[8];
#pragma unroll
            for (int i = 0; i < 16; i += 2) {
                const f32x2 e = (f32x2){c[i], c[i + 1]} * pre2;
                const f32x2 r = {__builtin_amdgcn_rcpf(e.x), __builtin_amdgcn_rcpf(e.y)};
                const unsigned qw = (unsigned)R.rq[i] | ((unsigned)R.rq[i + 1] << 16);
                const f32x2 qf = {__builtin_bit_cast(float, qw << 16), __builtin_bit_cast(float, qw & 0xffff0000u)};
                const f32x2 qd = qf * e, ki = (f32x2){kk[i], kk[i + 1]} * r, kt = ki * tot2;
                const unsigned wq = cvt_pk(qd.x, qd.y), wk = cvt_pk(ki.x, ki.y);
                const int p0 = 16 * seg + i, t0 = dir ? 63 - p0 : p0, t1 = dir ? t0 - 1 : t0 + 1;
                *(LAS bf16_t*)(lds + G_QD + t0 * 272 + sk * 2) = (bf16_t)(wq & 0xffff);
                *(LAS bf16_t*)(lds + G_QD + t1 * 272 + sk * 2) = (bf16_t)(wq >> 16);
                *(LAS bf16_t*)(lds + G_KIN + t0 * 272 + sk * 2) = (bf16_t)(wk & 0xffff);
                *(LAS bf16_t*)(lds + G_KIN + t1 * 272 + sk * 2) = (bf16_t)(wk >> 16);
                ko[i >> 1] = dir ? cvt_pk(kt.y, kt.x) : cvt_pk(kt.x, kt.y);
            }
            ldsp_t kp = lds + G_KOT + sk * 136 + (dir ? 48 - 16 * seg : 16 * seg) * 2;
#pragma unroll
            for (int j = 0; j < 4; ++j) { const u32x2 w = dir ? (u32x2){ko[7 - 2 * j - 1], ko[7 - 2 * j]} : (u32x2){ko[2 * j], ko[2 * j + 1]};
                *(LAS u32x2*)(kp + 8 * j) = dir ? (u32x2){ko[7 - 2 * j], ko[7 - 2 * j - 1]} : w; }
        }
        { int fu = n + 1 < NC ? ucode : unext; const int fn = n + 1 < NC ? n + 1 : 0; asm volatile("" : "+s"(fu)); if (fu >= 0) gla_fetch(A, R, fu, fn, tid); }
        WG_BARRIER();
        if (wid < 3) {
            const int cb = dir == 0 ? (wid >= 1 ? 1 : 0) : (wid == 2 ? 1 : 0);
            const int sb = dir == 0 ? (wid == 2 ? 1 : 0) : (wid >= 1 ? 1 : 0);
            f32x16 a = f32x16{};
#pragma unroll
            for (int half = 0; half < 2; ++half) {
                bf16x8 fa[4], fb[4];
#pragma unroll
                for (int k4 = 0; k4 < 4; ++k4) { const int ks = 4 * half + k4;
                    fa[k4] = *(const LAS bf16x8*)(lds + G_QD + (32 * cb + l31) * 272 + ks * 32 + hi * 16);
                    fb[k4] = *(const LAS bf16x8*)(lds + G_KIN + (32 * sb + l31) * 272 + ks * 32 + hi * 16); }
#pragma unroll
                for (int k4 = 0; k4 < 4; ++k4) a = __builtin_amdgcn_mfma_f32_32x32x16_bf16(fa[k4], fb[k4], a, 0, 0, 0);
                __builtin_amdgcn_sched_group_barrier(0x100, 8, 0);
                __builtin_amdgcn_sched_group_barrier(0x008, 4, 0);
            }
            const int s = 32 * sb + l31;
#pragma unroll
            for (int r = 0; r < 16; ++r) { const int cc = 32 * cb + crow(r, hi); const bool keep = dir == 0 ? (cc >= s) : (cc <= s);
                *(LAS bf16_t*)(lds + G_ATT + cc * 144 + s * 2) = f2bf(keep ? a[r] : 0.f); }
        } else if (wid == 3) {
            const int cb = dir == 0 ? 0 : 1, sb = dir == 0 ? 1 : 0;
            ldsp_t p = lds + G_ATT + (32 * cb + l31) * 144 + (32 * sb + 16 * hi) * 2;
            *(LAS u32x4*)(p) = (u32x4){0u, 0u, 0u, 0u}; *(LAS u32x4*)(p + 16) = (u32x4){0u, 0u, 0u, 0u};
        }
        WG_BARRIER();
        if (wid < 4) {
            const int cb = wid & 1, vbo = wid >> 1;
            f32x16 a = f32x16{};
            {
                bf16x8 fa[4]; u32x2 vx[4], vy[4];
#pragma unroll
                for (int ks = 0; ks < 4; ++ks) {
                    fa[ks] = *(const LAS bf16x8*)(lds + G_ATT + (32 * cb + l31) * 144 + ks * 32 + hi * 16);
                    ldsp_t p = lds + G_VT + (32 * vbo + l31) * 136 + ks * 32 + hi * 16;
                    vx[ks] = *(const LAS u32x2*)(p); vy[ks] = *(const LAS u32x2*)(p + 8);
                }
#pragma unroll
                for (int ks = 0; ks < 4; ++ks) a = __builtin_amdgcn_mfma_f32_32x32x16_bf16(fa[ks], __builtin_bit_cast(bf16x8, (u32x4){vx[ks].x, vx[ks].y, vy[ks].x, vy[ks].y}), a, 0, 0, 0);
                __builtin_amdgcn_sched_group_barrier(0x100, 8, 0);
                __builtin_amdgcn_sched_group_barrier(0x008, 4, 0);
            }
            ldsp_t stp = lds + (cur ? G_ST1 : G_ST0);
#pragma unroll
            for (int half = 0; half < 2; ++half) {
                bf16x8 fa[4], fb[4];
#pragma unroll
                for (int k4 = 0; k4 < 4; ++k4) { const int ks = 4 * half + k4;
                    fa[k4] = *(const LAS bf16x8*)(lds + G_QD + (32 * cb + l31) * 272 + ks * 32 + hi * 16);
                    fb[k4] = *(const LAS bf16x8*)(stp + (32 * vbo + l31) * 272 + ks * 32 + hi * 16); }
#pragma unroll
                for (int k4 = 0; k4 < 4; ++k4) a = __builtin_amdgcn_mfma_f32_32x32x16_bf16(fa[k4], fb[k4], a, 0, 0, 0);
                __builtin_amdgcn_sched_group_barrier(0x100, 8, 0);
                __builtin_amdgcn_sched_group_barrier(0x008, 4, 0);
            }
            bf16_t* op = obuf + (size_t)row0 * 1024 + h * 128 + vhalf * 64 + 32 * vbo + l31;
#pragma unroll
            for (int r = 0; r < 16; ++r) op[(size_t)(32 * cb + crow(r, hi)) * 1024] = f2bf(a[r]);
        }
        {
#pragma unroll
            for (int r = 0; r < 16; ++r) S[r] *= *(const LAS float*)(lds + G_DEC + (32 * kb + crow(r, hi)) * 4);
            u32x2 a0[4], a1[4], b0[4], b1[4];
#pragma unroll
            for (int ks = 0; ks < 4; ++ks) {
                ldsp_t pa = lds + G_KOT + (32 * kb + l31) * 136 + ks * 32 + hi * 16;
                ldsp_t pb = lds + G_VT + (32 * vb + l31) * 136 + ks * 32 + hi * 16;
                a0[ks] = *(const LAS u32x2*)(pa); a1[ks] = *(const LAS u32x2*)(pa + 8); b0[ks] = *(const LAS u32x2*)(pb); b1[ks] = *(const LAS u32x2*)(pb + 8);
            }
#pragma unroll
            for (int ks = 0; ks < 4; ++ks)
                S = __builtin_amdgcn_mfma_f32_32x32x16_bf16(__builtin_bit_cast(bf16x8, (u32x4){a0[ks].x, a0[ks].y, a1[ks].x, a1[ks].y}), __builtin_bit_cast(bf16x8, (u32x4){b0[ks].x, b0[ks].y, b1[ks].x, b1[ks].y}), S, 0, 0, 0);
            __builtin_amdgcn_sched_group_barrier(0x100, 8, 0);
            __builtin_amdgcn_sched_group_barrier(0x008, 4, 0);
            publish(cur ^ 1);
        }
        WG_BARRIER();
        cur ^= 1;
    }
    if (!stream) {
        float* sp = A.sout + ((size_t)(b * 2 + dir) * 8 + h) * 16384;
#pragma unroll
        for (int r = 0; r < 16; ++r) sp[(32 * kb + crow(r, hi)) * 128 + vhalf * 64 + 32 * vb + l31] = S[r];
    }
}

__device__ __forceinline__ void transpose_item(const float* W, int ldw, int scol, int k0, bf16_t* WT, int K, int drow, LAS float* scr, int lane) {
    const int kr = lane >> 3, c4 = lane & 7;
    f32x4 r[8];
#pragma unroll
    for (int i = 0; i < 8; ++i) r[i] = *(const f32x4*)(W + (size_t)(k0 + 8 * i + kr) * ldw + scol + 4 * c4);
#pragma unroll
    for (int i = 0; i < 8; ++i) { LAS float* d = scr + (8 * i + kr) * 33 + 4 * c4; d[0] = r[i].x; d[1] = r[i].y; d[2] = r[i].z; d[3] = r[i].w; }
    asm volatile("s_waitcnt lgkmcnt(0)" ::: "memory");
    const int c = lane & 7;
#pragma unroll
    for (int j = 0; j < 4; ++j) { const int n = (lane >> 3) + 8 * j; const LAS float* s = scr + (8 * c) * 33 + n;
        u32x4 o; o.x = cvt_pk(s[0 * 33], s[1 * 33]); o.y = cvt_pk(s[2 * 33], s[3 * 33]); o.z = cvt_pk(s[4 * 33], s[5 * 33]); o.w = cvt_pk(s[6 * 33], s[7 * 33]);
        *(u32x4*)(WT + (size_t)(drow + n) * K + k0 + 8 * c) = o; }
    asm volatile("s_waitcnt lgkmcnt(0)" ::: "memory");
}
__device__ __forceinline__ int qkv_src_col(int c) { const int tile = c >> 8, w = c & 255; return tile * 256 + 64 * ((w >> 5) & 3) + 32 * (w >> 7); }

__device__ __forceinline__ float cond_val(const Params& P, int g, int k) { const float x = g == 0 ? P.in[10][k] : P.in[2][(g - 1) * 1024 + k]; return x / (1.f + expf(-x)); }
__device__ __forceinline__ float mod_val(const Params& P, int li, int g, int ch, int col) {
    return ((const float*)(P.ws + WS_MODP))[((size_t)li * 5 + g) * 6144 + ch * 1024 + col];
}

__device__ __forceinline__ int layer_items(int l) { return (l == 0 ? 16 * 96 : (l == 3 ? 16 * 160 : 16 * 48)) + 16 * 32 + 16 * 176 + 44 * 32; }
__device__ __forceinline__ void convert_layer_item(const Params& P, unsigned char* ws, int l, int j, LAS float* scr, int lane) {
    const int NB = l == 0 ? 96 : (l == 3 ? 160 : 48), IM = 16 * NB;
    int r = j;
    if (r < IM) { const int kbk = r / NB, nb = r % NB; const int wi = l == 0 ? 18 : (l == 1 ? 27 : (l == 2 ? 32 : 36));
        bf16_t* dst = (bf16_t*)(ws + (l == 0 ? W_QKVA : (l == 1 ? W_QKVB : (l == 2 ? W_QKVC : W_IND))));
        transpose_item(P.in[wi], NB * 32, qkv_src_col(nb * 32), kbk * 64, dst, 1024, nb * 32, scr, lane); return; } r -= IM;
    if (r < 512) { const int kbk = r / 32, nb = r % 32; const int wi = l == 0 ? 19 : (l == 1 ? 28 : (l == 2 ? 33 : 37));
        transpose_item(P.in[wi], 1024, nb * 32, kbk * 64, (bf16_t*)(ws + W_O) + (size_t)l * 1048576, 1024, nb * 32, scr, lane); return; } r -= 512;
    if (r < 16 * 176) { const int kbk = r / 176, nb = r % 176; const int c = nb * 32, tile = c >> 8, w = c & 255, bj = w >> 7, jj = w & 127;
        transpose_item(P.in[bj ? 16 : 15] + (size_t)l * 1024 * 2816, 2816, tile * 128 + jj, kbk * 64, (bf16_t*)(ws + W_FF1) + (size_t)l * 5632 * 1024, 1024, nb * 32, scr, lane); return; } r -= 16 * 176;
    { const int kbk = r / 32, nb = r % 32;
        transpose_item(P.in[17] + (size_t)l * 2816 * 1024, 1024, nb * 32, kbk * 64, (bf16_t*)(ws + W_FF2) + (size_t)l * 1024 * 2816, 2816, nb * 32, scr, lane); }
}

__device__ __forceinline__ void phase_p0a(const Params& P, ldsp_t lds, int wid_s) {
    const int tid = FRESH_TID(wid_s), lane = tid & 63, wid = wid_s;
    const int gw = blockIdx.x * 8 + wid, NGW = gridDim.x * 8;
    LAS float* scr = (LAS float*)(lds + wid * 17408);
    unsigned char* ws = P.ws;
    if (blockIdx.x < 96) {
        LAS float* shc = (LAS float*)lds; LAS float* red = (LAS float*)(lds + 20480);
        for (int i = tid; i < 5 * 1024; i += NTHREADS) shc[i] = cond_val(P, i >> 10, i & 1023);
        WG_BARRIER();
        const int li = blockIdx.x / 24, jg = blockIdx.x % 24;
        const float* W = P.in[13] + ((size_t)li * 1024 + wid * 128) * 6144 + jg * 256 + 4 * lane;
        f32x4 a[5];
#pragma unroll
        for (int g = 0; g < 5; ++g) a[g] = (f32x4){0.f, 0.f, 0.f, 0.f};
        for (int kk = 0; kk < 128; kk += 8) {
            f32x4 w[8];
#pragma unroll
            for (int i = 0; i < 8; ++i) w[i] = *(const f32x4*)(W + (size_t)(kk + i) * 6144);
#pragma unroll
            for (int i = 0; i < 8; ++i)
#pragma unroll
                for (int g = 0; g < 5; ++g) a[g] += shc[g * 1024 + wid * 128 + kk + i] * w[i];
        }
#pragma unroll
        for (int g = 0; g < 5; ++g) *(LAS f32x4*)(red + (wid * 5 + g) * 256 + 4 * lane) = a[g];
        WG_BARRIER();
        float* mp = (float*)(ws + WS_MODP);
        for (int o = tid; o < 5 * 256; o += NTHREADS) {
            const int g = o >> 8, c = o & 255; float sum = P.in[14][li * 6144 + jg * 256 + c];
#pragma unroll
            for (int w = 0; w < 8; ++w) sum += red[(w * 5 + g) * 256 + c];
            mp[((size_t)li * 5 + g) * 6144 + jg * 256 + c] = sum;
        }
        WG_BARRIER();
    }
    for (int it = gw; it < layer_items(0); it += NGW) convert_layer_item(P, ws, 0, it, scr, lane);
    if (gridDim.x != 256) for (int l = 1; l < 4; ++l) for (int it = gw; it < layer_items(l); it += NGW) convert_layer_item(P, ws, l, it, scr, lane);
    {
        const int gt = blockIdx.x * NTHREADS + tid, NGT = gridDim.x * NTHREADS;
        for (int which = 0; which < 3; ++which) {
            const int KH = which == 0 ? 16 : 4; const float* src = P.in[which == 0 ? 3 : (which == 1 ? 5 : 7)];
            bf16_t* dst = (bf16_t*)(ws + (which == 0 ? CTX_KA : (which == 1 ? CTX_KB : CTX_KC)));
            const int n8 = 4 * KH * 512 * 8;
            for (int i = gt; i < n8; i += NGT) {
                const int c8 = i & 7, key = (i >> 3) & 511, kh = (i >> 12) % KH, b = (i >> 12) / KH;
                const float* s = src + ((size_t)(b * 512 + key) * KH + kh) * 64 + c8 * 8;
                const f32x4 x = *(const f32x4*)s, y = *(const f32x4*)(s + 4);
                u32x4 o; o.x = cvt_pk(x.x, x.y); o.y = cvt_pk(x.z, x.w); o.z = cvt_pk(y.x, y.y); o.w = cvt_pk(y.z, y.w);
                *(u32x4*)(dst + (size_t)i * 8) = o;
            }
        }
    }
    {
        for (int which = 0; which < 3; ++which) {
            const int VH = which == 0 ? 8 : 4, DV = which == 0 ? 128 : 64, NDB = DV / 64; const float* src = P.in[which == 0 ? 4 : (which == 1 ? 6 : 8)];
            bf16_t* dst = (bf16_t*)(ws + (which == 0 ? CTX_VA : (which == 1 ? CTX_VB : CTX_VC)));
            const int nit = 4 * VH * 8 * NDB;
            for (int it = gw; it < nit; it += NGW) {
                const int dbk = it % NDB, kbk = (it / NDB) & 7, vh = (it / (NDB * 8)) % VH, b = it / (NDB * 8 * VH);
                for (int k8 = 0; k8 < 64; k8 += 16) { float t[16];
#pragma unroll
                    for (int q = 0; q < 16; ++q) t[q] = src[((size_t)(b * 512 + kbk * 64 + k8 + q) * VH + vh) * DV + dbk * 64 + lane];
#pragma unroll
                    for (int q = 0; q < 16; ++q) scr[(k8 + q) * 65 + lane] = t[q]; }
                asm volatile("s_waitcnt lgkmcnt(0)" ::: "memory");
#pragma unroll 16
                for (int dd = 0; dd < 64; ++dd) dst[((size_t)(b * VH + vh) * DV + dbk * 64 + dd) * 512 + kbk * 64 + lane] = f2bf(scr[lane * 65 + dd]);
                asm volatile("s_waitcnt lgkmcnt(0)" ::: "memory");
            }
        }
    }
    if (blockIdx.x == (gridDim.x > 1 ? 1 : 0)) {
        float* sv = (float*)(ws + WS_SMALL);
        if (tid < 64) { sv[SV_QNA + tid] = P.in[20][tid]; sv[SV_KNA + tid] = P.in[21][tid]; sv[SV_QNB + tid] = P.in[29][tid]; sv[SV_KNB + tid] = P.in[30][tid]; sv[SV_QNC + tid] = P.in[34][tid]; sv[SV_KNC + tid] = P.in[35][tid]; }
        if (tid < 128) { sv[SV_SUBLN + tid] = P.in[22][tid]; sv[SV_GND + tid] = P.in[38][tid]; }
        if (tid < 16) sv[SV_SINK + tid] = P.in[31][tid];
        if (wid == 0) { const float d1 = wave_sum(P.in[23][lane] * P.in[24][lane]), d2 = wave_sum(P.in[25][lane] * P.in[26][lane]);
            const float lam_init = 0.8f - 0.6f;
            if (lane == 0) { sv[SV_LAM] = expf(d1) - expf(d2) + lam_init; sv[SV_OSC] = 1.f - lam_init; } }
        for (int i = tid; i < 2048; i += NTHREADS) { const int dir = i >> 10, k = i & 1023; const float* L = P.in[39] + (size_t)dir * 4096 + k;
            const float l0 = L[0], l1 = L[1024], l2 = L[2048], l3 = L[3072]; const float mx = fmaxf(fmaxf(l0, l1), fmaxf(l2, l3));
            const float e0 = expf(l0 - mx), e1 = expf(l1 - mx), e2 = expf(l2 - mx), e3 = expf(l3 - mx);
            sv[SV_LB + i] = (e1 + e2 + e3) / (e0 + e1 + e2 + e3); }
    }
    if (blockIdx.x == 0) {
        float* rc = (float*)(ws + WS_ROPE); float* rsn = rc + 1024;
        for (int i = tid; i < 1024; i += NTHREADS) { const int idx = i >> 4, fi = i & 15; const float inv = powf(10000.f, -(float)fi / 16.f); const float ang = (float)idx * inv; rc[i] = cosf(ang); rsn[i] = sinf(ang); }
    }
}

__device__ __forceinline__ void phase_p0b(const Params& P, ldsp_t lds, int wid_s) {
    const int tid = FRESH_TID(wid_s), lane = tid & 63, wid = wid_s;
    unsigned char* ws = P.ws;
    LAS float* sh = (LAS float*)lds;
    {
        float* T = (float*)(ws + WS_TAB);
        const int gt = blockIdx.x * NTHREADS + tid, NGT = gridDim.x * NTHREADS;
        for (int i = gt; i < 4 * 5 * 4 * 1024; i += NGT) {
            const int col = i & 1023, j = (i >> 10) & 3, g = (i >> 12) % 5, li = (i >> 12) / 5;
            float v;
            if (j == 0) v = P.in[11][li * 1024 + col] * (1.f + mod_val(P, li, g, 1, col));
            else if (j == 1) v = mod_val(P, li, g, 2, col);
            else if (j == 2) v = P.in[12][li * 1024 + col] * (1.f + mod_val(P, li, g, 4, col));
            else v = mod_val(P, li, g, 5, col);
            T[i] = v;
        }
    }
    {
        float* BIAS = (float*)(ws + WS_BIAS);
        LAS float* red = (LAS float*)(lds + 20480);
        for (int u = blockIdx.x; u < 132; u += gridDim.x) {
            int seg, tile;
            if (u < 12) { seg = 0; tile = u; } else if (u < 18) { seg = 2; tile = u - 12; } else if (u < 24) { seg = 4; tile = u - 18; } else if (u < 44) { seg = 6; tile = u - 24; }
            else { const int q = u - 44; seg = 2 * (q / 22) + 1; tile = q % 22; }
            const int li = seg >> 1, ffn = seg & 1;
            WG_BARRIER();
            for (int i = tid; i < 5 * 1024; i += NTHREADS) sh[i] = mod_val(P, li, i >> 10, ffn ? 3 : 0, i & 1023);
            WG_BARRIER();
            const int c = 4 * lane, bj = c >> 7;
            const float* W; int ldw;
            if (ffn) { W = P.in[bj ? 16 : 15] + (size_t)li * 1024 * 2816 + tile * 128 + (c & 127); ldw = 2816; }
            else { ldw = li == 0 ? 3072 : (li == 3 ? 5120 : 1536); W = P.in[li == 0 ? 18 : (li == 1 ? 27 : (li == 2 ? 32 : 36))] + tile * 256 + 64 * ((c >> 5) & 3) + 32 * bj + (c & 31); }
            W += (size_t)(wid * 128) * ldw;
            f32x4 a[5];
#pragma unroll
            for (int g = 0; g < 5; ++g) a[g] = (f32x4){0.f, 0.f, 0.f, 0.f};
            for (int kk = 0; kk < 128; kk += 8) {
                f32x4 w[8];
#pragma unroll
                for (int i = 0; i < 8; ++i) w[i] = *(const f32x4*)(W + (size_t)(kk + i) * ldw);
#pragma unroll
                for (int i = 0; i < 8; ++i)
#pragma unroll
                    for (int g = 0; g < 5; ++g) a[g] += sh[g * 1024 + wid * 128 + kk + i] * w[i];
            }
#pragma unroll
            for (int g = 0; g < 5; ++g) *(LAS f32x4*)(red + (wid * 5 + g) * 256 + 4 * lane) = a[g];
            WG_BARRIER();
            for (int o = tid; o < 5 * 256; o += NTHREADS) {
                const int g = o >> 8, cc = o & 255; float sum = 0.f;
#pragma unroll
                for (int w = 0; w < 8; ++w) sum += red[(w * 5 + g) * 256 + cc];
                BIAS[((size_t)seg * 5 + g) * 5632 + tile * 256 + cc] = sum;
            }
        }
        WG_BARRIER();
    }
    {
        for (int i = tid; i < 5 * 1024; i += NTHREADS) sh[i] = P.in[11][i & 1023] * (1.f + mod_val(P, 0, i >> 10, 1, i & 1023));
        WG_BARRIER();
        bf16_t* XS = (bf16_t*)(ws + WS_XS); float* RSS = (float*)(ws + WS_RSS);
        const int gw = blockIdx.x * 8 + wid, NGW = gridDim.x * 8;
        for (int row = gw; row < MROWS; row += NGW) {
            const float* xr = row < MP ? P.in[0] + (size_t)row * 1024 : P.in[1] + (size_t)(row - MP) * 1024;
            const int g = row < MP ? 0 : 1 + ((row - MP) >> 11);
            float ss = 0.f;
#pragma unroll
            for (int j = 0; j < 4; ++j) { const f32x4 x = *(const f32x4*)(xr + 256 * j + 4 * lane); ss += (x.x * x.x + x.y * x.y) + (x.z * x.z + x.w * x.w);
                const f32x4 c = *(const LAS f32x4*)(sh + g * 1024 + 256 * j + 4 * lane); const f32x4 y = x * c;
                u32x2 w; w.x = cvt_pk(y.x, y.y); w.y = cvt_pk(y.z, y.w); *(u32x2*)(XS + (size_t)row * 1024 + 256 * j + 4 * lane) = w; }
            ss = wave_sum(ss);
            if (lane == 0) *(f32x4*)(RSS + (size_t)row * 4) = (f32x4){ss, 0.f, 0.f, 0.f};
        }
        WG_BARRIER();
    }
}

__device__ __forceinline__ void phase_gnorm(const Params& P, int wid_s) {
    const int tid = FRESH_TID(wid_s), lane = tid & 63, wid = wid_s;
    const int gw = blockIdx.x * 8 + wid, NGW = gridDim.x * 8;
    const bf16_t* of = (const bf16_t*)(P.ws + WS_XS); const bf16_t* ob = (const bf16_t*)(P.ws + B_DOB); bf16_t* gb = (bf16_t*)(P.ws + B_DG);
    const float* gn = (const float*)(P.ws + WS_SMALL) + SV_GND;
    float gnv[16];
#pragma unroll
    for (int i = 0; i < 16; ++i) gnv[i] = gn[(lane & 7) * 16 + i];
    for (int row = gw; row < MROWS; row += NGW) {
        const size_t off = (size_t)row * 1024 + lane * 16;
        const u32x4 a0 = *(const u32x4*)(of + off), a1 = *(const u32x4*)(of + off + 8), b0 = *(const u32x4*)(ob + off), b1 = *(const u32x4*)(ob + off + 8), g0 = *(const u32x4*)(gb + off), g1 = *(const u32x4*)(gb + off + 8);
        float o[16], gg[16];
#pragma unroll
        for (int i = 0; i < 4; ++i) {
            o[2 * i] = bf2f(a0[i] & 0xffff) + bf2f(b0[i] & 0xffff); o[2 * i + 1] = bf2f(a0[i] >> 16) + bf2f(b0[i] >> 16);
            o[8 + 2 * i] = bf2f(a1[i] & 0xffff) + bf2f(b1[i] & 0xffff); o[8 + 2 * i + 1] = bf2f(a1[i] >> 16) + bf2f(b1[i] >> 16);
            gg[2 * i] = bf2f(g0[i] & 0xffff); gg[2 * i + 1] = bf2f(g0[i] >> 16); gg[8 + 2 * i] = bf2f(g1[i] & 0xffff); gg[8 + 2 * i + 1] = bf2f(g1[i] >> 16);
        }
        float ss = 0.f;
#pragma unroll
        for (int i = 0; i < 16; ++i) ss += o[i] * o[i];
        ss += __shfl_xor(ss, 1); ss += __shfl_xor(ss, 2); ss += __shfl_xor(ss, 4);
        const float r = rsqrtf(ss * (1.f / 128.f) + EPS);
        u32x4 w0, w1;
#pragma unroll
        for (int i = 0; i < 4; ++i) {
            w0[i] = cvt_pk(o[2 * i] * r * gnv[2 * i] * silu_f(gg[2 * i]), o[2 * i + 1] * r * gnv[2 * i + 1] * silu_f(gg[2 * i + 1]));
            w1[i] = cvt_pk(o[8 + 2 * i] * r * gnv[8 + 2 * i] * silu_f(gg[8 + 2 * i]), o[8 + 2 * i + 1] * r * gnv[8 + 2 * i + 1] * silu_f(gg[8 + 2 * i + 1]));
        }
        *(u32x4*)(gb + off) = w0; *(u32x4*)(gb + off + 8) = w1;
    }
}

typedef __attribute__((address_space(1))) unsigned gu32;
#define XB_TMO      128
#define XB_XCNT(j)  (256  + 64 * (j))
#define XB_XSUB(j)  (1280 + 64 * (j))
#define XB_XGEN(j)  (2304 + 64 * (j))
#define XB_TOP      3328
#define XB_TOPGEN   3392
#define XCD_BAR_WORDS 3456
#define XB_SPIN_CAP (1u << 18)

__device__ __forceinline__ unsigned xb_ld(unsigned* p)              { return __hip_atomic_load(p, __ATOMIC_RELAXED, __HIP_MEMORY_SCOPE_AGENT); }
__device__ __forceinline__ unsigned xb_add(unsigned* p, unsigned v) { return __hip_atomic_fetch_add(p, v, __ATOMIC_RELAXED, __HIP_MEMORY_SCOPE_AGENT); }
__device__ __forceinline__ unsigned xb_xcc_id() { return (unsigned)__builtin_amdgcn_s_getreg((3 << 11) | 20) & 0xFu; }
#define XB_SPIN(cond, bar) do { unsigned _sp = 0; while (cond) { __builtin_amdgcn_s_sleep(1); \
    if ((++_sp & 255u) == 0u) { if (xb_ld(&(bar)[XB_TMO])) break; if (_sp > XB_SPIN_CAP) { atomicAdd(&(bar)[XB_TMO], 1u); break; } } } } while (0)

struct XcdBarrier {
    unsigned* bar; unsigned x;
    volatile LAS unsigned* st;
};

__device__ __forceinline__ XcdBarrier xcd_barrier_post(unsigned* bar, volatile LAS unsigned* st, bool t0) {
    XcdBarrier b; b.bar = bar; b.x = xb_xcc_id(); b.st = st;
    if (t0) (void)xb_add(&bar[XB_XCNT(b.x)], 1u);
    return b;
}
__device__ __forceinline__ void xcd_barrier_complete(unsigned* bar, unsigned x, unsigned& nloc, unsigned& nx) {
    const unsigned G = gridDim.x * gridDim.y * gridDim.z;
    unsigned sum, cnt, mine, sp = 0u;
    for (;;) {
        sum = 0u; cnt = 0u; mine = 0u;
#pragma unroll
        for (unsigned j = 0; j < 16; ++j) { const unsigned c = xb_ld(&bar[XB_XCNT(j)]); sum += c; cnt += (c > 0u) ? 1u : 0u; mine = (j == x) ? c : mine; }
        if (sum == G) break;
        __builtin_amdgcn_s_sleep(1);
        if ((++sp & 255u) == 0u) { if (xb_ld(&bar[XB_TMO])) break; if (sp > XB_SPIN_CAP) { atomicAdd(&bar[XB_TMO], 1u); break; } }
    }
    nloc = mine > 0u ? mine : 1u; nx = cnt > 0u ? cnt : 1u;
}

__device__ __forceinline__ void xcd_census(const XcdBarrier& b) {
    OPAQUE_PTR(unsigned*, bar, b.bar);
    unsigned cnt = 0u, mine = 0u;
#pragma unroll 1
    for (unsigned j = 0; j < 16; ++j) { const unsigned c = xb_ld(&bar[256 + 64 * j]); cnt += (c > 0u) ? 1u : 0u; mine = (j == b.x) ? c : mine; }
    b.st[0] = mine > 0u ? mine : 1u; b.st[1] = cnt > 0u ? cnt : 1u;
}
__device__ __forceinline__ void xcd_barrier(const XcdBarrier& b, int wid_s) {
    asm volatile("s_waitcnt vmcnt(0)" ::: "memory");
    __syncthreads();
    if (wid_s == 0 && FRESH_TID(0) == 0) {
        OPAQUE_PTR(unsigned*, bar, b.bar);
        __builtin_amdgcn_s_waitcnt(0);
        const unsigned nloc = b.st[0], nx = b.st[1];
        const unsigned old = xb_add(&bar[XB_XSUB(b.x)], 1u);
        const unsigned gen = old / nloc;
        if (old + 1u == (gen + 1u) * nloc) {
            __builtin_amdgcn_fence(__ATOMIC_RELEASE, "agent");
            asm volatile("s_waitcnt vmcnt(0)" ::: "memory");
            const unsigned og = xb_add(&bar[XB_TOP], 1u);
            const unsigned tg = og / nx;
            if (og + 1u == (tg + 1u) * nx) xb_add(&bar[XB_TOPGEN], 1u);
            else XB_SPIN(xb_ld(&bar[XB_TOPGEN]) == tg, bar);
            __builtin_amdgcn_fence(__ATOMIC_ACQUIRE, "agent");
            xb_add(&bar[XB_XGEN(b.x)], 1u);
            asm volatile("s_waitcnt vmcnt(0)" ::: "memory");
        } else {
            XB_SPIN(xb_ld(&bar[XB_XGEN(b.x)]) == gen, bar);
            __builtin_amdgcn_fence(__ATOMIC_ACQUIRE, "agent");
            asm volatile("s_waitcnt vmcnt(0)" ::: "memory");
        }
    }
    __syncthreads();
}

constexpr int NPHASES = 26;
__global__ void __launch_bounds__(NTHREADS, 2) mega_fwd(Params P) {
    extern __shared__ __attribute__((aligned(16))) unsigned char lds_raw[];
    ldsp_t lds = (ldsp_t)lds_raw;
    cg::grid_group grid = cg::this_grid();
    const int lo = P.ph_lo, hi = P.ph_hi;
    bool started = false;
    volatile LAS unsigned* bst = (volatile LAS unsigned*)(lds + (LDS_BYTES - 64));
    const int wid_s = __builtin_amdgcn_readfirstlane((int)threadIdx.x >> 6);
    if (wid_s == 0 && FRESH_TID(0) < 2) bst[FRESH_TID(0)] = 0u;
    __syncthreads();
    XcdBarrier xbar = xcd_barrier_post((unsigned*)P.ws, bst, wid_s == 0 && FRESH_TID(0) == 0);
    int nseam = 0;
#define PHASE(id) if (lo <= (id) && (id) < hi)
#define SEAM() do { if (started) { if (nseam == 0) { grid.sync(); if (wid_s == 0 && FRESH_TID(0) == 0) xcd_census(xbar); } else xcd_barrier(xbar, wid_s); ++nseam; } started = true; } while (0)

    PHASE(0) { SEAM(); phase_p0a(P, lds, wid_s); }
    PHASE(1) { SEAM(); phase_p0b(P, lds, wid_s); }

    for (int li = 0; li < 4; ++li) {
        const int pb = 2 + 6 * li;
        PHASE(pb + 0) {
            SEAM();
            {
            OPAQUE_PTR(unsigned char*, ws, P.ws); OPAQUE_PTR(float*, outp, P.out);
            if (li == 0) {
                pg8::Gemm g{(const bf16_t*)(ws + WS_XS), (const bf16_t*)(ws + W_QKVA), MROWS, 3072, 1024}; pg8::StaticOrder S; S.init(MROWS, 3072, gridDim.x, (int)blockIdx.x);
                EpiQKV<0> E{ws, outp, li};
                pg8::gemm_phase<EpiQKV<0>, pg8::StaticOrder, true, true>(lds, g, S, E, wid_s);
            } else if (li == 1 || li == 2) {
                pg8::Gemm g{(const bf16_t*)(ws + WS_XS), (const bf16_t*)(ws + (li == 1 ? W_QKVB : W_QKVC)), MROWS, 1536, 1024}; pg8::StaticOrder S; S.init(MROWS, 1536, gridDim.x, (int)blockIdx.x);
                EpiQKV<1> E{ws, outp, li};
                pg8::gemm_phase<EpiQKV<1>, pg8::StaticOrder, true, true>(lds, g, S, E, wid_s);
            } else {
                pg8::Gemm g{(const bf16_t*)(ws + WS_XS), (const bf16_t*)(ws + W_IND), MROWS, 5120, 1024}; pg8::StaticOrder S; S.init(MROWS, 5120, gridDim.x, (int)blockIdx.x);
                EpiInD E{ws};
                pg8::gemm_phase<EpiInD, pg8::StaticOrder, true, true>(lds, g, S, E, wid_s);
            }
            }
        }
        PHASE(pb + 1) {
            SEAM();
            {
            OPAQUE_PTR(unsigned char*, ws, P.ws); OPAQUE_PTR(float*, outp, P.out);
            const float* sv = (const float*)(ws + WS_SMALL);
            int gdx = (int)gridDim.x, bix = (int)blockIdx.x; LAUNDER_S(gdx); LAUNDER_S(bix);
            if (li < 3) {
                AttnArgs A;
                A.Q = (const bf16_t*)(ws + B_Q); A.Kp = (const bf16_t*)(ws + B_K); A.Ks = (const bf16_t*)(ws + B_K + 16 * MiB); A.Vtp = (const bf16_t*)(ws + B_V); A.Vts = (const bf16_t*)(ws + B_V + 16 * MiB);
                A.cK = (const bf16_t*)(ws + (li == 0 ? CTX_KA : (li == 1 ? CTX_KB : CTX_KC))); A.cVt = (const bf16_t*)(ws + (li == 0 ? CTX_VA : (li == 1 ? CTX_VB : CTX_VC)));
                A.O = (bf16_t*)(ws + B_O); A.sink = li == 1 ? sv + SV_SINK : nullptr; A.window = li == 1 ? 1 : 0; A.lam = sv[SV_LAM]; A.osc = sv[SV_OSC]; A.subln = sv + SV_SUBLN;
                const int xcd = bix & 7, idx = bix >> 3, nrd = (gdx == 256) ? 4 : 0;
                if (li == 0) {
                    for (int r = 0; r < nrd; ++r) {
                        if (r < 2) { const int pair = 16 * r + 2 * xcd + (idx >> 4); attn_unit_rs<0>(lds, A, 1, pair >> 3, pair & 7, idx & 15, wid_s); }
                        else { const int pair = 128 * (r - 2) + 16 * xcd + (idx >> 1); attn_unit_rs<0>(lds, A, 0, pair >> 3, pair & 7, idx & 1, wid_s); }
                    }
                    if (nrd == 0) for (int u = bix; u < 1024; u += gdx) {
                        if (u < 512) attn_unit_rs<0>(lds, A, 1, u >> 7, (u >> 4) & 7, u & 15, wid_s);
                        else { const int v = u - 512; attn_unit_rs<0>(lds, A, 0, v >> 4, (v >> 1) & 7, v & 1, wid_s); }
                    }
                } else {
                    for (int r = 0; r < nrd; ++r) {
                        if (r < 2) { const int pair = 8 * r + xcd; attn_unit_rs<1>(lds, A, 1, pair >> 2, pair & 3, idx, wid_s); }
                        else { const int pair = 64 * (r - 2) + 8 * xcd + (idx >> 2); attn_unit_rs<1>(lds, A, 0, pair >> 2, pair & 3, idx & 3, wid_s); }
                    }
                    if (nrd == 0) for (int u = bix; u < 1024; u += gdx) {
                        if (u < 512) attn_unit_rs<1>(lds, A, 1, u >> 7, (u >> 5) & 3, u & 31, wid_s);
                        else { const int v = u - 512; attn_unit_rs<1>(lds, A, 0, v >> 4, (v >> 2) & 3, v & 3, wid_s); }
                    }
                }
            } else {
                GlaArgs A{(const bf16_t*)(ws + B_DQ), (const bf16_t*)(ws + B_DV), (const _Float16*)(ws + B_DLF), (bf16_t*)(ws + WS_XS), (bf16_t*)(ws + B_DOB), P.in[9], outp + OUT_SD};
                GlaRegs R;
                const bool bal = gdx == 256; const int nun = bal ? (bix < 128 ? 2 : 7) : (1152 - bix + gdx - 1) / gdx;
                auto unit_at = [&](int k) { return bal ? (bix < 128 ? (k == 0 ? bix : 1024 + bix) : bix + 128 * k) : bix + k * gdx; };
                gla_fetch(A, R, unit_at(0), 0, FRESH_TID(wid_s));
                for (int k = 0; k < nun; ++k) gla_unit(lds, A, unit_at(k), k + 1 < nun ? unit_at(k + 1) : -1, R, wid_s);
            }
            }
        }
        PHASE(pb + 2) { if (li == 3) { SEAM(); phase_gnorm(P, wid_s); } }
        PHASE(pb + 3) {
            SEAM();
            OPAQUE_PTR(unsigned char*, ws, P.ws); OPAQUE_PTR(float*, outp, P.out);
            pg8::Gemm g{(const bf16_t*)(ws + (li == 3 ? B_DG : B_O)), (const bf16_t*)(ws + W_O) + (size_t)li * 1048576, MROWS, 1024, 1024}; pg8::StaticOrder S; S.init(MROWS, 1024, gridDim.x, (int)blockIdx.x);
            EpiRes E{P.in[0], P.in[1], ws, outp, li, 0};
            pg8::gemm_phase<EpiRes, pg8::StaticOrder, false, true>(lds, g, S, E, wid_s);
        }
        PHASE(pb + 4) {
            SEAM();
            OPAQUE_PTR(unsigned char*, ws, P.ws);
            pg8::Gemm g{(const bf16_t*)(ws + WS_XS), (const bf16_t*)(ws + W_FF1) + (size_t)li * 5632 * 1024, MROWS, 5632, 1024}; pg8::StaticOrder S; S.init(MROWS, 5632, gridDim.x, (int)blockIdx.x);
            stage_epi_rb(lds, S, (const float*)(ws + WS_RSS) + (size_t)(2 * li + 1) * MROWS * 4, (const float*)(ws + WS_BIAS) + (size_t)(2 * li + 1) * 5 * 5632, 5632, wid_s);
            EpiSwiGLU E{ws, li, lds};
            pg8::gemm_phase<EpiSwiGLU, pg8::StaticOrder, true, true>(lds, g, S, E, wid_s);
            int gdc = (int)gridDim.x, bic = (int)blockIdx.x; LAUNDER_S(gdc); LAUNDER_S(bic);
            if (li < 3 && gdc == 256 && bic >= 128) {
                const int tid_c = FRESH_TID(wid_s); const int lane = tid_c & 63, wv = wid_s, gwv = (bic - 128) * 8 + wv;
                LAS float* scr = (LAS float*)(lds + wv * 17408);
                const int nit = layer_items(li + 1);
                for (int it = gwv; it < nit; it += 1024) convert_layer_item(P, ws, li + 1, it, scr, lane);
            }
        }
        PHASE(pb + 5) {
            SEAM();
            OPAQUE_PTR(unsigned char*, ws, P.ws); OPAQUE_PTR(float*, outp, P.out);
            pg8::Gemm g{(const bf16_t*)(ws + B_H), (const bf16_t*)(ws + W_FF2) + (size_t)li * 1024 * 2816, MROWS, 1024, DFF}; pg8::StaticOrder S; S.init(MROWS, 1024, gridDim.x, (int)blockIdx.x);
            EpiRes E{P.in[0], P.in[1], ws, outp, li, 1};
            pg8::gemm_phase<EpiRes, pg8::StaticOrder, false, true, 32>(lds, g, S, E, wid_s);
        }
    }
#undef PHASE
#undef SEAM
}


#ifndef N_LAUNCH_MODE
#define N_LAUNCH_MODE 1
#endif
#ifndef MAX_PHASE
#define MAX_PHASE NPHASES
#endif
extern "C" void kernel_launch(void* const* d_in, const int* in_sizes, int n_in, void* d_out, int out_size, void* d_ws, size_t ws_size, hipStream_t stream) {
    static int grid = 0;
    if (grid == 0) {
        int dev = 0, cus = 0, per_cu = 0;
        (void)hipGetDevice(&dev);
        (void)hipDeviceGetAttribute(&cus, hipDeviceAttributeMultiprocessorCount, dev);
        (void)hipFuncSetAttribute((const void*)mega_fwd, hipFuncAttributeMaxDynamicSharedMemorySize, LDS_BYTES);
        (void)hipOccupancyMaxActiveBlocksPerMultiprocessor(&per_cu, (const void*)mega_fwd, NTHREADS, LDS_BYTES);
        (void)hipGetLastError();
        grid = cus * (per_cu < 1 ? 1 : per_cu);
        if (grid != 256) fprintf(stderr, "kernel_launch: grid %d (cus %d per_cu %d): this kernel is built for 256 resident workgroups\n", grid, cus, per_cu);
        if (n_in != 40 || ws_size < WS_END) fprintf(stderr, "kernel_launch: n_in %d ws %zu (need %zu)\n", n_in, ws_size, (size_t)WS_END);
        if (grid > 256) grid = 256;
    }
    Params p{};
    for (int i = 0; i < 40; ++i) p.in[i] = (const float*)d_in[i];
    p.out = (float*)d_out; p.ws = (unsigned char*)d_ws;
#if N_LAUNCH_MODE == 1
    p.ph_lo = 0; p.ph_hi = NPHASES;
    (void)hipMemsetAsync(d_ws, 0, 16384, stream);
    void* args[] = {&p};
    hipError_t e = hipLaunchCooperativeKernel((const void*)mega_fwd, dim3(grid), dim3(NTHREADS), args, LDS_BYTES, stream);
    if (e != hipSuccess) fprintf(stderr, "cooperative launch failed: %s (grid %d)\n", hipGetErrorString(e), grid);
#else
    for (int ph = 0; ph < MAX_PHASE; ++ph) {
        const int li = ph >= 2 ? (ph - 2) / 6 : -1, sub = ph >= 2 ? (ph - 2) % 6 : -1;
        if (sub == 2 && li != 3) continue;
        p.ph_lo = ph; p.ph_hi = ph + 1;
        hipLaunchKernelGGL(mega_fwd, dim3(grid), dim3(NTHREADS), LDS_BYTES, stream, p);
    }
#endif
}
```

Baseline: 2.402 ms.

## Rebalance GEMM tails with half-tile units, rework barriers, residual epilogue and prologue split

Bundles several unrelated changes. The QKV GEMM for layers 1 and 2 now runs a first full-tile pass, then a half-tile pass so the tail wave is spread across all 256 blocks. The residual epilogue prefetches the bf16 residual, rescales it by the reciprocal of the previous gate-table entry, and writes the residual only in the final fp32 case. The XCD barrier releases each XCD directly through per-XCD counters with cache invalidation, and the census now waits until all blocks have registered. Also included: a remapped row ordering for M tiles and HGRN2 units, a prologue split between block groups, a simpler max reduction, and deeper unrolling of the small conditioning matmul. The residual changes the buffer it holds and its precision path, and the barrier changes risk correctness if the census misses blocks.

```diff
diff --git a/kernel.hip b/kernel.hip
--- a/kernel.hip
+++ b/kernel.hip
@@ -16,22 +16,33 @@
 __host__ __device__ __forceinline__ void stage_rc(int b, int& R, int& C) { const int st = b / 1024, sb = b % 1024, swz = sb ^ (((sb >> 9) & 1) << 5); R = (st >> 1) * 16 + swz / 64; C = (st & 1) * 32 + (swz % 64) / 2; }
 __host__ __device__ __forceinline__ int perm32(int rho) { const int n = rho >> 4, i = rho & 15; return 8 * (i >> 2) + 4 * n + (i & 3); }
 
-struct Unit { int pm, pn, idx; };
+struct Unit { int pm, pn, idx, half; };
 struct Gemm { const bf16_t* A; const bf16_t* Bt; int M, N, K; };
 
 struct StaticOrder {
     int nM, nN, nwg, G, c;
     __host__ __device__ void init(int M, int N, int G_, int c_) { nM = M / BM; nN = N / BM; nwg = nM * nN; G = G_; c = c_; }
+    __host__ __device__ void decode(long L, Unit& u) const {
+        int wgid = (int)L; { const int q = nwg / NXCD, r = nwg % NXCD, xcd = wgid % NXCD, off = wgid / NXCD; wgid = (xcd < r ? xcd * (q + 1) : r * (q + 1) + (xcd - r) * q) + off; }
+        const int nig = WGM * nN, gid = wgid / nig, fm = gid * WGM, gsz = (nM - fm) < WGM ? (nM - fm) : WGM;
+        u.pm = fm + ((wgid % nig) % gsz); u.pn = (wgid % nig) / gsz; u.half = -1;
+        if (nM == 64) { const int x_ = u.pm >> 3, j_ = u.pm & 7; u.pm = j_ < 4 ? 4 * x_ + j_ : 32 + 4 * x_ + (j_ - 4); }
+    }
     __host__ __device__ bool next(int i, Unit& u) const {
         const long L = (long)i * G + c; if (L >= nwg) return false;
-        int wgid = (int)L; { const int q = nwg / NXCD, r = nwg % NXCD, xcd = wgid % NXCD, off = wgid / NXCD; wgid = (xcd < r ? xcd * (q + 1) : r * (q + 1) + (xcd - r) * q) + off; }
-        const int nig = WGM * nN, gid = wgid / nig, fm = gid * WGM, gsz = (nM - fm) < WGM ? (nM - fm) : WGM;
-        u.pm = fm + ((wgid % nig) % gsz); u.pn = (wgid % nig) / gsz; u.idx = i; return true;
+        decode(L, u); u.idx = i; return true;
     }
     __device__ __forceinline__ void a_ready(const Unit&) const {}
     __device__ __forceinline__ void done(const Unit&) const {}
 };
-template <class Epi, class Sched, bool ALIGN_EPI = false, bool SP2 = false, int KROT = 0>
+struct FirstOrder : StaticOrder { __device__ bool next(int i, Unit& u) const { return i == 0 && StaticOrder::next(0, u); } };
+struct HalfOrder : StaticOrder {
+    __device__ bool next(int i, Unit& u) const {
+        if (i != 0) return false;
+        const int x = c & 7, ii = c >> 3; decode((long)(32 + (ii >> 1)) * 8 + x, u); u.idx = 0; u.half = ii & 1; return true;
+    }
+};
+template <class Epi, class Sched, bool ALIGN_EPI = false, bool SP2 = false, int KROT = 0, bool HALFU = false>
 __device__ __forceinline__ void gemm_phase(PG8_LAS unsigned char* lds, const Gemm g, const Sched& S, const Epi& E, int wid_s) {
     unsigned msk_o = ~0u; asm volatile("" : "+s"(msk_o)); int tid_l = (int)__builtin_amdgcn_mbcnt_hi(msk_o, __builtin_amdgcn_mbcnt_lo(msk_o, 0u)); tid_l += wid_s * 64;
     int wid_o = wid_s; asm volatile("" : "+s"(wid_o));
@@ -70,7 +81,7 @@
 #pragma unroll
                 for (int n = 0; n < 2; ++n) acc[a][b][m][n] = (f32x4){0.f, 0.f, 0.f, 0.f};
     bf16x8 At[4][2], B0[2][2], B1[2][2];
-    const char* cA = (const char*)g.A + (size_t)cur.pm * tstep; const char* cB = (const char*)g.Bt + (size_t)cur.pn * tstep;
+    const char* cA = (const char*)g.A + (size_t)cur.pm * tstep + (cur.half > 0 ? hstep : (size_t)0); const char* cB = (const char*)g.Bt + (size_t)cur.pn * tstep;
     if constexpr (KROT != 0) { cA += (size_t)KROT * kstep; cB += (size_t)KROT * kstep; }
     S.a_ready(cur);
     if constexpr (SP2) {
@@ -88,7 +99,7 @@
     }
     for (;;) {
         const bool has_next = S.next(ui + 1, nxt);
-        const char* nA = has_next ? (const char*)g.A + (size_t)nxt.pm * tstep : cA; const char* nB = has_next ? (const char*)g.Bt + (size_t)nxt.pn * tstep : cB;
+        const char* nA = has_next ? (const char*)g.A + (size_t)nxt.pm * tstep + (nxt.half > 0 ? hstep : (size_t)0) : cA; const char* nB = has_next ? (const char*)g.Bt + (size_t)nxt.pn * tstep : cB;
         for (int t = 0; t < nt; t += 2) {
             const bool last = (t == nt - 2);
             const char* a1 = cA + (size_t)(t + 1) * kstep;
@@ -99,12 +110,12 @@
             if constexpr (SP2) {
             PG8_LDB(B0, 0, 0); PG8_LDB(B1, 0, 1); PG8_SCHED; PG8_LDA(At, 0, 0); PG8_STAGE(PG8_SA(1, 1), a1 + hstep, voffA);
             PG8_WAIT_V(8); PG8_WAIT_L(0); PG8_BAR; PG8_MMA(0, 0, At, B0); PG8_MMA(0, 1, At, B1); PG8_BAR; PG8_SCHED;
-            PG8_LDA(At, 0, 1); PG8_STAGE(PG8_SB(0, 0), b2, voffB); PG8_STAGE(PG8_SB(0, 1), b2 + hstep, voffB); PG8_STAGE(PG8_SA(0, 0), a2, voffA);
-            PG8_WAIT_V(8); PG8_WAIT_L(0); PG8_BAR; PG8_MMA(1, 0, At, B0); PG8_MMA(1, 1, At, B1); PG8_BAR; PG8_SCHED;
+            if constexpr (!HALFU) PG8_LDA(At, 0, 1); PG8_STAGE(PG8_SB(0, 0), b2, voffB); PG8_STAGE(PG8_SB(0, 1), b2 + hstep, voffB); PG8_STAGE(PG8_SA(0, 0), a2, voffA);
+            PG8_WAIT_V(8); PG8_WAIT_L(0); PG8_BAR; if constexpr (!HALFU) { PG8_MMA(1, 0, At, B0); PG8_MMA(1, 1, At, B1); } PG8_BAR; PG8_SCHED;
             PG8_LDB(B0, 1, 0); PG8_LDB(B1, 1, 1); PG8_SCHED; PG8_LDA(At, 1, 0); PG8_STAGE(PG8_SA(0, 1), a2 + hstep, voffA);
             PG8_WAIT_V(8); PG8_WAIT_L(0); PG8_BAR; PG8_MMA(0, 0, At, B0); PG8_MMA(0, 1, At, B1); PG8_BAR; PG8_SCHED;
-            PG8_LDA(At, 1, 1); PG8_STAGE(PG8_SB(1, 0), b3, voffB); PG8_STAGE(PG8_SB(1, 1), b3 + hstep, voffB); PG8_STAGE(PG8_SA(1, 0), a3, voffA);
-            PG8_WAIT_V(8); PG8_WAIT_L(0); PG8_BAR; PG8_MMA(1, 0, At, B0); PG8_MMA(1, 1, At, B1); PG8_BAR; PG8_SCHED;
+            if constexpr (!HALFU) PG8_LDA(At, 1, 1); PG8_STAGE(PG8_SB(1, 0), b3, voffB); PG8_STAGE(PG8_SB(1, 1), b3 + hstep, voffB); PG8_STAGE(PG8_SA(1, 0), a3, voffA);
+            PG8_WAIT_V(8); PG8_WAIT_L(0); PG8_BAR; if constexpr (!HALFU) { PG8_MMA(1, 0, At, B0); PG8_MMA(1, 1, At, B1); } PG8_BAR; PG8_SCHED;
             } else {
             PG8_LDB(B0, 0, 0); PG8_SCHED; PG8_LDA(At, 0, 0); PG8_STAGE(PG8_SA(1, 1), a1 + hstep, voffA);
             PG8_WAIT_L(8); PG8_BAR; PG8_WAIT_L(0); PG8_MMA(0, 0, At, B0); PG8_BAR; PG8_SCHED;
@@ -258,7 +269,7 @@
 #pragma unroll
         for (int ai = 0; ai < 2; ++ai)
 #pragma unroll
-            for (int m = 0; m < 4; ++m) rsv[ai][m] = rstd_of(rss, u.pm * 256 + ai * 128 + wr * 64 + m * 16 + fr);
+            for (int m = 0; m < 4; ++m) rsv[ai][m] = rstd_of(rss, u.pm * 256 + (u.half > 0 ? 128 : 0) + ai * 128 + wr * 64 + m * 16 + fr);
         float ifr[2][4];
 #pragma unroll
         for (int n = 0; n < 2; ++n)
@@ -277,7 +288,8 @@
         for (int ai = 0; ai < 2; ++ai)
 #pragma unroll
             for (int m = 0; m < 4; ++m) {
-                const int row = u.pm * 256 + ai * 128 + wr * 64 + m * 16 + fr;
+                if (ai == 1 && u.half >= 0) continue;
+                const int row = u.pm * 256 + (u.half > 0 ? 128 : 0) + ai * 128 + wr * 64 + m * 16 + fr;
                 const float rs = rsv[ai][m];
                 const int b = sample ? ((row - MP) >> 11) : (row >> 8), t = sample ? ((row - MP) & 2047) : (row & 255);
                 const int T = sample ? 2048 : 256;
@@ -456,12 +468,13 @@
         const float* TAB = (const float*)(ws + WS_TAB);
         const float* gate = TAB + (size_t)li * 5 * 4096 + (ffn ? 3072 : 1024);
         const float* cs = ffn ? (li < 3 ? TAB + (size_t)(li + 1) * 5 * 4096 : (const float*)nullptr) : TAB + (size_t)li * 5 * 4096 + 2048;
+        const float* csp = TAB + (size_t)li * 5 * 4096 + (ffn ? 2048 : 0);
         bf16_t* xs = (bf16_t*)(ws + WS_XS);
         float* rss_out = (float*)(ws + WS_RSS) + (size_t)(ffn ? (li < 3 ? 2 * li + 2 : 7) : 2 * li + 1) * MROWS * 4;
         LAS float* P = (LAS float*)lds;
         const bool src_f32 = (li == 0 && !ffn), dst_f32 = (li == 3 && ffn);
         const float* xbase = (u.pm < 32) ? (xin_p + (size_t)(u.pm * 256) * 1024) : (xin_s + (size_t)(u.pm * 256 - MP) * 1024);
-        bf16_t* xb = (bf16_t*)(ws + WS_XB) + (size_t)(u.pm * 256) * 1024;
+        bf16_t* xb = xs + (size_t)(u.pm * 256) * 1024;
         float* xo = X + (size_t)(u.pm * 256) * 1024;
         float ss[2][4];
 #pragma unroll
@@ -470,9 +483,20 @@
             for (int m = 0; m < 4; ++m) ss[ai][m] = 0.f;
 #pragma unroll
         for (int bj = 0; bj < 2; ++bj) {
+            const int col = pn * 256 + bj * 128 + wc * 32 + 8 * fq;
+            u32x4 rx[2][4];
+            if (!src_f32) {
+#pragma unroll
+                for (int ai = 0; ai < 2; ++ai)
+#pragma unroll
+                    for (int m = 0; m < 4; ++m) rx[ai][m] = *(const u32x4*)(xb + (size_t)(ai * 128 + wr * 64 + m * 16 + fr) * 1024 + col);
+            }
             asm volatile("" ::: "memory");
-            const int col = pn * 256 + bj * 128 + wc * 32 + 8 * fq;
             const f32x4 g0 = *(const f32x4*)(gate + (size_t)grp * 4096 + col), g1 = *(const f32x4*)(gate + (size_t)grp * 4096 + col + 4);
+            f32x4 r0 = {0.f, 0.f, 0.f, 0.f}, r1 = {0.f, 0.f, 0.f, 0.f};
+            if (!src_f32) { const f32x4 p0 = *(const f32x4*)(csp + (size_t)grp * 4096 + col), p1 = *(const f32x4*)(csp + (size_t)grp * 4096 + col + 4);
+#pragma unroll
+                for (int e = 0; e < 4; ++e) { r0[e] = p0[e] != 0.f ? __builtin_amdgcn_rcpf(p0[e]) : 0.f; r1[e] = p1[e] != 0.f ? __builtin_amdgcn_rcpf(p1[e]) : 0.f; } }
             const f32x4 c0 = cs ? *(const f32x4*)(cs + (size_t)grp * 4096 + col) : (f32x4){0.f, 0.f, 0.f, 0.f}, c1 = cs ? *(const f32x4*)(cs + (size_t)grp * 4096 + col + 4) : (f32x4){0.f, 0.f, 0.f, 0.f};
 #pragma unroll
             for (int ai = 0; ai < 2; ++ai)
@@ -481,11 +505,10 @@
                     const int rl = ai * 128 + wr * 64 + m * 16 + fr;
                     f32x4 x0, x1;
                     if (src_f32) { x0 = *(const f32x4*)(xbase + (size_t)rl * 1024 + col); x1 = *(const f32x4*)(xbase + (size_t)rl * 1024 + col + 4); }
-                    else { const u32x4 w = *(const u32x4*)(xb + (size_t)rl * 1024 + col);
-                        x0 = (f32x4){bf2f(w.x & 0xffff), bf2f(w.x >> 16), bf2f(w.y & 0xffff), bf2f(w.y >> 16)}; x1 = (f32x4){bf2f(w.z & 0xffff), bf2f(w.z >> 16), bf2f(w.w & 0xffff), bf2f(w.w >> 16)}; }
+                    else { const u32x4 w = rx[ai][m];
+                        x0 = (f32x4){bf2f(w.x & 0xffff), bf2f(w.x >> 16), bf2f(w.y & 0xffff), bf2f(w.y >> 16)} * r0; x1 = (f32x4){bf2f(w.z & 0xffff), bf2f(w.z >> 16), bf2f(w.w & 0xffff), bf2f(w.w >> 16)} * r1; }
                     const f32x4 n0 = x0 + g0 * acc[ai][bj][m][0], n1 = x1 + g1 * acc[ai][bj][m][1];
-                    { if (dst_f32) { *(f32x4*)(xo + (size_t)rl * 1024 + col) = n0; *(f32x4*)(xo + (size_t)rl * 1024 + col + 4) = n1; }
-                                else { u32x4 w; w.x = cvt_pk(n0.x, n0.y); w.y = cvt_pk(n0.z, n0.w); w.z = cvt_pk(n1.x, n1.y); w.w = cvt_pk(n1.z, n1.w); *(u32x4*)(xb + (size_t)rl * 1024 + col) = w; } }
+                    if (dst_f32) { *(f32x4*)(xo + (size_t)rl * 1024 + col) = n0; *(f32x4*)(xo + (size_t)rl * 1024 + col + 4) = n1; }
                     if (cs) {
                         ss[ai][m] += ((n0.x * n0.x + n0.y * n0.y) + (n0.z * n0.z + n0.w * n0.w)) + ((n1.x * n1.x + n1.y * n1.y) + (n1.z * n1.z + n1.w * n1.w));
                         const f32x4 y0 = n0 * c0, y1 = n1 * c1; u32x4 w; w.x = cvt_pk(y0.x, y0.y); w.y = cvt_pk(y0.z, y0.w); w.z = cvt_pk(y1.x, y1.y); w.w = cvt_pk(y1.z, y1.w);
@@ -582,13 +605,14 @@
         }
     };
     auto row_max = [&](f32x16& C0, f32x16& C1) {
-        asm volatile("s_nop 15\n\ts_nop 7" : "+v"(C0), "+v"(C1));
-        float a = max3f(C0[0], C0[1], C1[0]), bb = max3f(C0[2], C0[3], C1[1]); a = max3f(a, C1[2], C1[3]);
-#pragma unroll
-        for (int r = 4; r < 16; r += 4) { a = max3f(a, C0[r], C0[r + 1]); bb = max3f(bb, C0[r + 2], C0[r + 3]); a = max3f(a, C1[r], C1[r + 1]); bb = max3f(bb, C1[r + 2], C1[r + 3]); }
-        float mx = max3f(a, bb, bb);
+#define AT_MX3(a, b, c) __builtin_fmaxf(__builtin_fmaxf((a), (b)), (c))
+        float a = AT_MX3(C0[0], C0[1], C1[0]), bb = AT_MX3(C0[2], C0[3], C1[1]); a = AT_MX3(a, C1[2], C1[3]);
+#pragma unroll
+        for (int r = 4; r < 16; r += 4) { a = AT_MX3(a, C0[r], C0[r + 1]); bb = AT_MX3(bb, C0[r + 2], C0[r + 3]); a = AT_MX3(a, C1[r], C1[r + 1]); bb = AT_MX3(bb, C1[r + 2], C1[r + 3]); }
+#undef AT_MX3
+        float mx = __builtin_fmaxf(a, bb);
         const auto rr = __builtin_amdgcn_permlane32_swap(__float_as_uint(mx), __float_as_uint(mx), false, false);
-        return fmaxf(__uint_as_float(rr[0]), __uint_as_float(rr[1]));
+        return __builtin_fmaxf(__uint_as_float(rr[0]), __uint_as_float(rr[1]));
     };
     auto step_end = [&]() { asm volatile("s_waitcnt lgkmcnt(0)\n\ts_barrier" ::: "memory"); };
     f32x16 pA0, pA1, pB0, pB1;
@@ -948,12 +972,12 @@
         f32x4 a[5];
 #pragma unroll
         for (int g = 0; g < 5; ++g) a[g] = (f32x4){0.f, 0.f, 0.f, 0.f};
-        for (int kk = 0; kk < 128; kk += 8) {
-            f32x4 w[8];
-#pragma unroll
-            for (int i = 0; i < 8; ++i) w[i] = *(const f32x4*)(W + (size_t)(kk + i) * 6144);
-#pragma unroll
-            for (int i = 0; i < 8; ++i)
+        for (int kk = 0; kk < 128; kk += 16) {
+            f32x4 w[16];
+#pragma unroll
+            for (int i = 0; i < 16; ++i) w[i] = *(const f32x4*)(W + (size_t)(kk + i) * 6144);
+#pragma unroll
+            for (int i = 0; i < 16; ++i)
 #pragma unroll
                 for (int g = 0; g < 5; ++g) a[g] += shc[g * 1024 + wid * 128 + kk + i] * w[i];
         }
@@ -969,11 +993,19 @@
         }
         WG_BARRIER();
     }
-    for (int it = gw; it < layer_items(0); it += NGW) convert_layer_item(P, ws, 0, it, scr, lane);
+    if (gridDim.x == 256) {
+        const int nit0 = layer_items(0);
+        for (int base = 0, rnd = 0; base < nit0; ++rnd) {
+            const bool all = (rnd & 1) == 0; const int nw = all ? 2048 : 1280; const int my = all ? gw : (blockIdx.x >= 96 ? gw - 768 : -1);
+            if (my >= 0 && base + my < nit0) convert_layer_item(P, ws, 0, base + my, scr, lane);
+            base += nw;
+        }
+    } else for (int it = gw; it < layer_items(0); it += NGW) convert_layer_item(P, ws, 0, it, scr, lane);
     if (gridDim.x != 256) for (int l = 1; l < 4; ++l) for (int it = gw; it < layer_items(l); it += NGW) convert_layer_item(P, ws, l, it, scr, lane);
     {
-        const int gt = blockIdx.x * NTHREADS + tid, NGT = gridDim.x * NTHREADS;
-        for (int which = 0; which < 3; ++which) {
+        const bool late = gridDim.x == 256;
+        const int gt = late ? ((int)blockIdx.x - 96) * NTHREADS + tid : blockIdx.x * NTHREADS + tid, NGT = late ? 160 * NTHREADS : gridDim.x * NTHREADS;
+        if (gt >= 0) for (int which = 0; which < 3; ++which) {
             const int KH = which == 0 ? 16 : 4; const float* src = P.in[which == 0 ? 3 : (which == 1 ? 5 : 7)];
             bf16_t* dst = (bf16_t*)(ws + (which == 0 ? CTX_KA : (which == 1 ? CTX_KB : CTX_KC)));
             const int n8 = 4 * KH * 512 * 8;
@@ -990,8 +1022,8 @@
         for (int which = 0; which < 3; ++which) {
             const int VH = which == 0 ? 8 : 4, DV = which == 0 ? 128 : 64, NDB = DV / 64; const float* src = P.in[which == 0 ? 4 : (which == 1 ? 6 : 8)];
             bf16_t* dst = (bf16_t*)(ws + (which == 0 ? CTX_VA : (which == 1 ? CTX_VB : CTX_VC)));
-            const int nit = 4 * VH * 8 * NDB;
-            for (int it = gw; it < nit; it += NGW) {
+            const int nit = 4 * VH * 8 * NDB; const bool late = gridDim.x == 256; const int gwv = late ? gw - 768 : gw, ngwv = late ? 1280 : NGW;
+            if (gwv >= 0) for (int it = gwv; it < nit; it += ngwv) {
                 const int dbk = it % NDB, kbk = (it / NDB) & 7, vh = (it / (NDB * 8)) % VH, b = it / (NDB * 8 * VH);
                 for (int k8 = 0; k8 < 64; k8 += 16) { float t[16];
 #pragma unroll
@@ -1104,7 +1136,7 @@
 __device__ __forceinline__ void phase_gnorm(const Params& P, int wid_s) {
     const int tid = FRESH_TID(wid_s), lane = tid & 63, wid = wid_s;
     const int gw = blockIdx.x * 8 + wid, NGW = gridDim.x * 8;
-    const bf16_t* of = (const bf16_t*)(P.ws + WS_XS); const bf16_t* ob = (const bf16_t*)(P.ws + B_DOB); bf16_t* gb = (bf16_t*)(P.ws + B_DG);
+    const bf16_t* of = (const bf16_t*)(P.ws + WS_XB); const bf16_t* ob = (const bf16_t*)(P.ws + B_DOB); bf16_t* gb = (bf16_t*)(P.ws + B_DG);
     const float* gn = (const float*)(P.ws + WS_SMALL) + SV_GND;
     float gnv[16];
 #pragma unroll
@@ -1176,10 +1208,17 @@
 
 __device__ __forceinline__ void xcd_census(const XcdBarrier& b) {
     OPAQUE_PTR(unsigned*, bar, b.bar);
-    unsigned cnt = 0u, mine = 0u;
+    const unsigned G = gridDim.x * gridDim.y * gridDim.z;
+    unsigned sum, cnt, mine, msk, sp = 0u;
+    for (;;) {
+        sum = 0u; cnt = 0u; mine = 0u; msk = 0u;
 #pragma unroll 1
-    for (unsigned j = 0; j < 16; ++j) { const unsigned c = xb_ld(&bar[256 + 64 * j]); cnt += (c > 0u) ? 1u : 0u; mine = (j == b.x) ? c : mine; }
-    b.st[0] = mine > 0u ? mine : 1u; b.st[1] = cnt > 0u ? cnt : 1u;
+        for (unsigned j = 0; j < 16; ++j) { const unsigned c = xb_ld(&bar[256 + 64 * j]); sum += c; cnt += (c > 0u) ? 1u : 0u; msk |= (c > 0u) ? (1u << j) : 0u; mine = (j == b.x) ? c : mine; }
+        if (sum == G) break;
+        __builtin_amdgcn_s_sleep(1);
+        if ((++sp & 255u) == 0u) { if (xb_ld(&bar[XB_TMO])) break; if (sp > XB_SPIN_CAP) { atomicAdd(&bar[XB_TMO], 1u); break; } }
+    }
+    b.st[0] = mine > 0u ? mine : 1u; b.st[1] = cnt > 0u ? cnt : 1u; b.st[2] = msk | (1u << b.x);
 }
 __device__ __forceinline__ void xcd_barrier(const XcdBarrier& b, int wid_s) {
     asm volatile("s_waitcnt vmcnt(0)" ::: "memory");
@@ -1195,14 +1234,16 @@
             asm volatile("s_waitcnt vmcnt(0)" ::: "memory");
             const unsigned og = xb_add(&bar[XB_TOP], 1u);
             const unsigned tg = og / nx;
-            if (og + 1u == (tg + 1u) * nx) xb_add(&bar[XB_TOPGEN], 1u);
-            else XB_SPIN(xb_ld(&bar[XB_TOPGEN]) == tg, bar);
-            __builtin_amdgcn_fence(__ATOMIC_ACQUIRE, "agent");
-            xb_add(&bar[XB_XGEN(b.x)], 1u);
+            asm volatile("buffer_inv sc1" ::: "memory");
+            if (og + 1u == (tg + 1u) * nx) {
+                const unsigned msk = b.st[2];
+#pragma unroll 1
+                for (unsigned j = 0; j < 16; ++j) if ((msk >> j) & 1u) xb_add(&bar[2304 + 64 * j], 1u);
+            } else XB_SPIN(xb_ld(&bar[XB_XGEN(b.x)]) == gen, bar);
             asm volatile("s_waitcnt vmcnt(0)" ::: "memory");
         } else {
+            asm volatile("buffer_inv sc1" ::: "memory");
             XB_SPIN(xb_ld(&bar[XB_XGEN(b.x)]) == gen, bar);
-            __builtin_amdgcn_fence(__ATOMIC_ACQUIRE, "agent");
             asm volatile("s_waitcnt vmcnt(0)" ::: "memory");
         }
     }
@@ -1223,10 +1264,12 @@
     XcdBarrier xbar = xcd_barrier_post((unsigned*)P.ws, bst, wid_s == 0 && FRESH_TID(0) == 0);
     int nseam = 0;
 #define PHASE(id) if (lo <= (id) && (id) < hi)
-#define SEAM() do { if (started) { if (nseam == 0) { grid.sync(); if (wid_s == 0 && FRESH_TID(0) == 0) xcd_census(xbar); } else xcd_barrier(xbar, wid_s); ++nseam; } started = true; } while (0)
+#define SEAM() do { if (started) { xcd_barrier(xbar, wid_s); ++nseam; } started = true; } while (0)
 
     PHASE(0) { SEAM(); phase_p0a(P, lds, wid_s); }
-    PHASE(1) { SEAM(); phase_p0b(P, lds, wid_s); }
+    PHASE(1) { if (P.ph_hi < 0) grid.sync();
+               if (started && wid_s == 0 && FRESH_TID(0) == 0) xcd_census(xbar);
+               SEAM(); phase_p0b(P, lds, wid_s); }
 
     for (int li = 0; li < 4; ++li) {
         const int pb = 2 + 6 * li;
@@ -1239,9 +1282,12 @@
                 EpiQKV<0> E{ws, outp, li};
                 pg8::gemm_phase<EpiQKV<0>, pg8::StaticOrder, true, true>(lds, g, S, E, wid_s);
             } else if (li == 1 || li == 2) {
-                pg8::Gemm g{(const bf16_t*)(ws + WS_XS), (const bf16_t*)(ws + (li == 1 ? W_QKVB : W_QKVC)), MROWS, 1536, 1024}; pg8::StaticOrder S; S.init(MROWS, 1536, gridDim.x, (int)blockIdx.x);
+                pg8::Gemm g{(const bf16_t*)(ws + WS_XS), (const bf16_t*)(ws + (li == 1 ? W_QKVB : W_QKVC)), MROWS, 1536, 1024};
                 EpiQKV<1> E{ws, outp, li};
-                pg8::gemm_phase<EpiQKV<1>, pg8::StaticOrder, true, true>(lds, g, S, E, wid_s);
+                if (gridDim.x == 256) {
+                    pg8::FirstOrder S1; S1.init(MROWS, 1536, 256, (int)blockIdx.x); pg8::gemm_phase<EpiQKV<1>, pg8::FirstOrder, true, true>(lds, g, S1, E, wid_s);
+                    pg8::HalfOrder S2; S2.init(MROWS, 1536, 256, (int)blockIdx.x); pg8::gemm_phase<EpiQKV<1>, pg8::HalfOrder, true, true, 0, true>(lds, g, S2, E, wid_s);
+                } else { pg8::StaticOrder S; S.init(MROWS, 1536, gridDim.x, (int)blockIdx.x); pg8::gemm_phase<EpiQKV<1>, pg8::StaticOrder, true, true>(lds, g, S, E, wid_s); }
             } else {
                 pg8::Gemm g{(const bf16_t*)(ws + WS_XS), (const bf16_t*)(ws + W_IND), MROWS, 5120, 1024}; pg8::StaticOrder S; S.init(MROWS, 5120, gridDim.x, (int)blockIdx.x);
                 EpiInD E{ws};
@@ -1281,10 +1327,11 @@
                     }
                 }
             } else {
-                GlaArgs A{(const bf16_t*)(ws + B_DQ), (const bf16_t*)(ws + B_DV), (const _Float16*)(ws + B_DLF), (bf16_t*)(ws + WS_XS), (bf16_t*)(ws + B_DOB), P.in[9], outp + OUT_SD};
+                GlaArgs A{(const bf16_t*)(ws + B_DQ), (const bf16_t*)(ws + B_DV), (const _Float16*)(ws + B_DLF), (bf16_t*)(ws + WS_XB), (bf16_t*)(ws + B_DOB), P.in[9], outp + OUT_SD};
                 GlaRegs R;
                 const bool bal = gdx == 256; const int nun = bal ? (bix < 128 ? 2 : 7) : (1152 - bix + gdx - 1) / gdx;
-                auto unit_at = [&](int k) { return bal ? (bix < 128 ? (k == 0 ? bix : 1024 + bix) : bix + 128 * k) : bix + k * gdx; };
+                auto rl7 = [](int u) { const int i_ = (u >> 3) & 15; return (u & ~127) | ((i_ >> 2) << 5) | ((u & 7) << 2) | (((i_ >> 1) & 1) << 1) | (i_ & 1); };
+                auto unit_at = [&](int k) { return bal ? rl7(bix < 128 ? (k == 0 ? bix : 1024 + bix) : bix + 128 * k) : bix + k * gdx; };
                 gla_fetch(A, R, unit_at(0), 0, FRESH_TID(wid_s));
                 for (int k = 0; k < nun; ++k) gla_unit(lds, A, unit_at(k), k + 1 < nun ? unit_at(k + 1) : -1, R, wid_s);
             }
```

New measurement: 2.253 ms (median of 2 runs). -6.2%, faster.
